# Performance work log

Measured on AMD Instinct MI355X. Metric: run time of the kernel, lower is better.

The kernel has to match this reference:

```python
"""Hybrid diffusion / flow-matching backbone: 2 trunk layers over latent tokens with a context prefix.

Layer 0 (even): bidirectional S5 state-space head groups + Conformer convolution head groups,
one combined input projection, outputs concatenated into one output projection.
Layer 1 (odd): multi-scale centred pooling mixer (PoolFormer style, 4 channel groups).
Every layer: squared-ReLU MLP. adaLN-style shift/scale/gate from SiLU(c) (latent) or SiLU(c_ctx) (context).

Inputs:  x (BATCH, SEQ, D_MODEL), c (BATCH, D_MODEL), ctx (BATCH, CTX_LEN, D_MODEL), c_ctx (D_MODEL,), parameters.
Output:  (BATCH, SEQ, D_MODEL) latent stream after the final RMSNorm.
"""
import math
import jax, jax.numpy as jnp
from jax import lax

D_MODEL = 1024
BATCH = 1
SEQ = 16384
DEPTH = 2

GRID_W = 64
CTX_LEN = 256
N_EVEN = (DEPTH + 1) // 2
N_ODD = DEPTH // 2
S5_WIDTH = D_MODEL // 2
S5_H = 16
S5_GROUPS = S5_WIDTH // S5_H
S5_P = 64
CONV_WIDTH = D_MODEL - S5_WIDTH
CONV_K = 31
IN_EVEN = S5_WIDTH + 2 * CONV_WIDTH
POOL_WINDOWS = (2, 4, 8, 16)
POOL_GROUPS = len(POOL_WINDOWS)
POOL_CH = D_MODEL // POOL_GROUPS
D_FF = 4 * D_MODEL
N_MOD = 6
EPS = 1e-6
DT_MIN = 1e-3
DT_MAX = 1e-1
LAMBDA_RE_MAX = -1e-4


def rms_norm(x, g):
    xf = x.astype(jnp.float32)
    y = xf * lax.rsqrt(jnp.mean(xf * xf, axis=-1, keepdims=True) + EPS)
    return (y * g.astype(jnp.float32)).astype(x.dtype)


def layer_norm(x, g, b):
    xf = x.astype(jnp.float32)
    xc = xf - jnp.mean(xf, axis=-1, keepdims=True)
    var = jnp.mean(xc * xc, axis=-1, keepdims=True)
    y = xc * lax.rsqrt(var + EPS) * g.astype(jnp.float32) + b.astype(jnp.float32)
    return y.astype(x.dtype)


def modulate(h, shift, scale):
    return h * (1 + scale[:, None]) + shift[:, None]


def ada_mod(cvec, w, b, dtype):
    m = jax.nn.silu(cvec.astype(jnp.float32)) @ w.astype(jnp.float32) + b.astype(jnp.float32)
    return jnp.split(m.astype(dtype), N_MOD, axis=-1)


def grid_pos_embed(rows, dtype):
    row = jnp.repeat(jnp.arange(rows, dtype=jnp.float32), GRID_W)
    col = jnp.tile(jnp.arange(GRID_W, dtype=jnp.float32), rows)
    quarter = D_MODEL // 4
    omega = 1.0 / (10000.0 ** (jnp.arange(quarter, dtype=jnp.float32) / quarter))
    def emb(pos):
        ang = pos[:, None] * omega[None, :]
        return jnp.concatenate([jnp.sin(ang), jnp.cos(ang)], axis=-1)
    return jnp.concatenate([emb(row), emb(col)], axis=-1).astype(dtype)


def s5_discretize(lam_re, lam_im, log_step, b_re, b_im, c_re, c_im):
    lam = lax.complex(jnp.minimum(lam_re.astype(jnp.float32), LAMBDA_RE_MAX), lam_im.astype(jnp.float32))
    dt = jnp.exp(log_step.astype(jnp.float32))[:, None]
    lam_bar = jnp.exp(lam * dt)
    b = lax.complex(b_re.astype(jnp.float32), b_im.astype(jnp.float32))
    b_bar = ((lam_bar - 1.0) / lam)[..., None] * b
    cm = lax.complex(c_re.astype(jnp.float32), c_im.astype(jnp.float32))
    return lam_bar, b_bar, cm


def _ssm_combine(left, right):
    a_l, b_l = left
    a_r, b_r = right
    return a_r * a_l, a_r * b_l + b_r


def s5_scan(ug, lam_bar, b_bar, cm, s0):
    bu = jnp.einsum('blgh,gph->blgp', ug.astype(jnp.complex64), b_bar)
    bu = bu.at[:, 0].add(lam_bar[None] * s0)
    a = jnp.broadcast_to(lam_bar, bu.shape)
    _, states = lax.associative_scan(_ssm_combine, (a, bu), axis=1)
    y = jnp.einsum('blgp,ghp->blgh', states, cm).real
    return y, states[:, -1]


def even_mixer(h, ep, s0_f, s0_b):
    (w_in, w_out, lam_re, lam_im, log_step, b_re, b_im, c_re, c_im,
     d_skip, w_glu, conv_w, conv_b, ln_g, ln_b) = ep
    bsz, length, _ = h.shape
    z = h @ w_in
    u = z[..., :S5_WIDTH]
    v = z[..., S5_WIDTH:S5_WIDTH + CONV_WIDTH]
    gt = z[..., S5_WIDTH + CONV_WIDTH:]
    uf = u.astype(jnp.float32)
    ug = uf.reshape(bsz, length, S5_GROUPS, S5_H)
    lb_f, bb_f, cm_f = s5_discretize(lam_re[0], lam_im[0], log_step[0], b_re[0], b_im[0], c_re[0], c_im[0])
    lb_b, bb_b, cm_b = s5_discretize(lam_re[1], lam_im[1], log_step[1], b_re[1], b_im[1], c_re[1], c_im[1])
    y_f, s_f = s5_scan(ug, lb_f, bb_f, cm_f, s0_f)
    y_b, s_b = s5_scan(jnp.flip(ug, axis=1), lb_b, bb_b, cm_b, s0_b)
    ya = (y_f + jnp.flip(y_b, axis=1)).reshape(bsz, length, S5_WIDTH) + d_skip.astype(jnp.float32) * uf
    ya = jax.nn.gelu(ya)
    ya = ya * jax.nn.sigmoid(ya @ w_glu.astype(jnp.float32))
    vb = v * jax.nn.sigmoid(gt)
    vb = lax.conv_general_dilated(vb, conv_w.astype(vb.dtype)[:, None, :], window_strides=(1,),
                                  padding=[(CONV_K // 2, CONV_K // 2)],
                                  dimension_numbers=('NWC', 'WIO', 'NWC'),
                                  feature_group_count=CONV_WIDTH) + conv_b
    vb = jax.nn.silu(layer_norm(vb, ln_g, ln_b))
    y = jnp.concatenate([ya.astype(h.dtype), vb], axis=-1) @ w_out
    return y, s_f, s_b


def centred_mean_minus_self(xg, win):
    bsz, length, ch = xg.shape
    left = win // 2
    right = win - 1 - left
    cs = jnp.concatenate([jnp.zeros((bsz, 1, ch), xg.dtype), jnp.cumsum(xg, axis=1)], axis=1)
    t = jnp.arange(length)
    lo = jnp.maximum(t - left, 0)
    hi = jnp.minimum(t + right, length - 1)
    s = jnp.take(cs, hi + 1, axis=1) - jnp.take(cs, lo, axis=1)
    cnt = (hi - lo + 1).astype(jnp.float32)[None, :, None]
    return s / cnt - xg


def pool_mixer(h, pool_w, pool_b, pool_scale):
    hf = h.astype(jnp.float32)
    outs = []
    for gi, win in enumerate(POOL_WINDOWS):
        hg = hf[..., gi * POOL_CH:(gi + 1) * POOL_CH]
        pg = centred_mean_minus_self(hg, win)
        outs.append(pg @ pool_w[gi].astype(jnp.float32) + pool_b[gi].astype(jnp.float32))
    y = jnp.concatenate(outs, axis=-1) * pool_scale.astype(jnp.float32)
    return y.astype(h.dtype)


def sq_relu_mlp(h, w1, w2):
    return jnp.square(jax.nn.relu(h @ w1)) @ w2


def setup_inputs(seed: int = 0) -> dict:
    key = jax.random.key(seed)
    ks = jax.random.split(key, 32)
    f32 = jnp.float32
    def nrm(k, shape, s):
        return jax.random.normal(k, shape, f32) * s
    n_idx = jnp.arange(S5_P, dtype=f32)
    return {
        'x': nrm(ks[0], (BATCH, SEQ, D_MODEL), 1.0),
        'c': nrm(ks[1], (BATCH, D_MODEL), 1.0),
        'ctx': nrm(ks[2], (BATCH, CTX_LEN, D_MODEL), 1.0),
        'c_ctx': nrm(ks[3], (D_MODEL,), 1.0),
        'w_ada': nrm(ks[4], (DEPTH, D_MODEL, N_MOD * D_MODEL), 0.5 * D_MODEL ** -0.5),
        'b_ada': nrm(ks[5], (DEPTH, N_MOD * D_MODEL), 0.02),
        'norm_mix_g': 1.0 + nrm(ks[6], (DEPTH, D_MODEL), 0.02),
        'norm_mlp_g': 1.0 + nrm(ks[7], (DEPTH, D_MODEL), 0.02),
        'w_in': nrm(ks[8], (N_EVEN, D_MODEL, IN_EVEN), D_MODEL ** -0.5),
        'w_out': nrm(ks[9], (N_EVEN, D_MODEL, D_MODEL), D_MODEL ** -0.5),
        's5_lam_re': -0.5 + nrm(ks[10], (N_EVEN, 2, S5_GROUPS, S5_P), 0.01),
        's5_lam_im': math.pi * n_idx + nrm(ks[11], (N_EVEN, 2, S5_GROUPS, S5_P), 0.01),
        's5_log_step': jax.random.uniform(ks[12], (N_EVEN, 2, S5_GROUPS), f32,
                                          minval=math.log(DT_MIN), maxval=math.log(DT_MAX)),
        's5_b_re': nrm(ks[13], (N_EVEN, 2, S5_GROUPS, S5_P, S5_H), (2 * S5_H) ** -0.5),
        's5_b_im': nrm(ks[14], (N_EVEN, 2, S5_GROUPS, S5_P, S5_H), (2 * S5_H) ** -0.5),
        's5_c_re': nrm(ks[15], (N_EVEN, 2, S5_GROUPS, S5_H, S5_P), S5_P ** -0.5),
        's5_c_im': nrm(ks[16], (N_EVEN, 2, S5_GROUPS, S5_H, S5_P), S5_P ** -0.5),
        's5_d': nrm(ks[17], (N_EVEN, S5_WIDTH), 0.5),
        's5_w_glu': nrm(ks[18], (N_EVEN, S5_WIDTH, S5_WIDTH), S5_WIDTH ** -0.5),
        'conv_w': nrm(ks[19], (N_EVEN, CONV_K, CONV_WIDTH), CONV_K ** -0.5),
        'conv_b': nrm(ks[20], (N_EVEN, CONV_WIDTH), 0.02),
        'conv_ln_g': 1.0 + nrm(ks[21], (N_EVEN, CONV_WIDTH), 0.02),
        'conv_ln_b': nrm(ks[22], (N_EVEN, CONV_WIDTH), 0.02),
        'pool_w': nrm(ks[23], (N_ODD, POOL_GROUPS, POOL_CH, POOL_CH), POOL_CH ** -0.5),
        'pool_b': nrm(ks[24], (N_ODD, POOL_GROUPS, POOL_CH), 0.02),
        'pool_scale': 1.0 + nrm(ks[25], (N_ODD, D_MODEL), 0.1),
        'mlp_w1': nrm(ks[26], (DEPTH, D_MODEL, D_FF), D_MODEL ** -0.5),
        'mlp_w2': nrm(ks[27], (DEPTH, D_FF, D_MODEL), D_FF ** -0.5),
        'final_g': 1.0 + nrm(ks[28], (D_MODEL,), 0.02),
    }


def reference(x, c, ctx, c_ctx, w_ada, b_ada, norm_mix_g, norm_mlp_g, w_in, w_out,
              s5_lam_re, s5_lam_im, s5_log_step, s5_b_re, s5_b_im, s5_c_re, s5_c_im,
              s5_d, s5_w_glu, conv_w, conv_b, conv_ln_g, conv_ln_b,
              pool_w, pool_b, pool_scale, mlp_w1, mlp_w2, final_g):
    bsz, length, _ = x.shape
    ROWS = length // GRID_W
    h = x + grid_pos_embed(ROWS, x.dtype)[None]
    hc = ctx
    for i in range(DEPTH):
        j = i // 2
        ctx_next = i < DEPTH - 1
        sh1, sc1, g1, sh2, sc2, g2 = ada_mod(c, w_ada[i], b_ada[i], h.dtype)
        n_x = modulate(rms_norm(h, norm_mix_g[i]), sh1, sc1)
        if i % 2 == 0 or ctx_next:
            csh1, csc1, cg1, csh2, csc2, cg2 = ada_mod(c_ctx[None], w_ada[i], b_ada[i], hc.dtype)
            n_c = modulate(rms_norm(hc, norm_mix_g[i]), csh1, csc1)
        if i % 2 == 0:
            ep = (w_in[j], w_out[j], s5_lam_re[j], s5_lam_im[j], s5_log_step[j],
                  s5_b_re[j], s5_b_im[j], s5_c_re[j], s5_c_im[j], s5_d[j], s5_w_glu[j],
                  conv_w[j], conv_b[j], conv_ln_g[j], conv_ln_b[j])
            zeros = jnp.zeros((hc.shape[0], S5_GROUPS, S5_P), jnp.complex64)
            y_c, s_f, s_b = even_mixer(n_c, ep, zeros, zeros)
            y_x, _, _ = even_mixer(n_x, ep, s_f, s_b)
        else:
            y_x = pool_mixer(n_x, pool_w[j], pool_b[j], pool_scale[j])
            if ctx_next:
                y_c = pool_mixer(n_c, pool_w[j], pool_b[j], pool_scale[j])
        h = h + g1[:, None] * y_x
        h = h + g2[:, None] * sq_relu_mlp(modulate(rms_norm(h, norm_mlp_g[i]), sh2, sc2), mlp_w1[i], mlp_w2[i])
        if ctx_next:
            hc = hc + cg1[:, None] * y_c
            hc = hc + cg2[:, None] * sq_relu_mlp(modulate(rms_norm(hc, norm_mlp_g[i]), csh2, csc2), mlp_w1[i], mlp_w2[i])
    return rms_norm(h, final_g)
```

## Files before the change

### kernel.hip

```cpp
#include <hip/hip_runtime.h>
#include <hip/hip_cooperative_groups.h>
#include <cstdio>
namespace cg = cooperative_groups;

#define LAS __attribute__((address_space(3)))
typedef unsigned short bf16_t;
typedef short bf16x8 __attribute__((ext_vector_type(8)));
typedef float f32x4 __attribute__((ext_vector_type(4)));
typedef float f32x2 __attribute__((ext_vector_type(2)));
typedef unsigned u32x4 __attribute__((ext_vector_type(4)));
typedef unsigned u32x2 __attribute__((ext_vector_type(2)));

constexpr int L = 16384, D = 1024, NCTX = 256, MROWS = L + NCTX, DFF = 4096;
constexpr int TCH = 32;
constexpr int NCH = L / TCH;
constexpr int UGR = 768, UGK = 768;
constexpr int NTHR = 512, NWAVES = 8;
constexpr int LDS_BYTES = 136 * 1024;
constexpr int XCD_BAR_WORDS_C = 3456;
constexpr int LDS_BARST_OFF = LDS_BYTES - 16;

constexpr size_t WS_WIN = 0;
constexpr size_t WS_WOUT = WS_WIN + (size_t)1536 * 1024 * 2;
constexpr size_t WS_WGLU = WS_WOUT + (size_t)1024 * 1024 * 2;
constexpr size_t WS_W1 = WS_WGLU + (size_t)512 * 512 * 2;
constexpr size_t WS_W2 = WS_W1 + (size_t)2 * 4096 * 1024 * 2;
constexpr size_t WS_WPOOL = WS_W2 + (size_t)2 * 4096 * 1024 * 2;
constexpr size_t WS_MOD = WS_WPOOL + (size_t)4 * 256 * 256 * 2;
constexpr size_t WS_PR = WS_MOD + (size_t)3 * 6144 * 4;
constexpr size_t WS_PC = WS_PR + (size_t)256 * 512 * 4;
constexpr size_t WS_LAMT = WS_PC + (size_t)64 * 512 * 4;
constexpr size_t WS_LPG = WS_LAMT + (size_t)64 * 64 * 8;
constexpr size_t WS_BBG = WS_LPG + (size_t)64 * 33 * 64 * 8;
constexpr size_t WS_KTG = WS_BBG + (size_t)64 * 64 * 16 * 8;
constexpr size_t WS_BAR = WS_KTG + (size_t)64 * 32 * 256 * 4;
constexpr size_t WS_BUFA = WS_BAR + (size_t)XCD_BAR_WORDS_C * 4;
constexpr size_t WS_SLOC = WS_BUFA + (size_t)MROWS * 1024 * 2;
constexpr size_t WS_BIG = WS_SLOC + (size_t)32 * UGR * 256 * 4;
constexpr size_t WS_HD = WS_BIG;
constexpr size_t WS_UG = WS_BIG;
constexpr size_t WS_ZVG = WS_UG + (size_t)32 * UGR * UGK * 2;
constexpr size_t WS_YA = WS_ZVG + (size_t)L * 1024 * 2;
constexpr size_t WS_MMAT = WS_YA + (size_t)L * 512 * 2;
constexpr size_t WS_HMAT = WS_MMAT + (size_t)32 * 512 * 768 * 2;
constexpr size_t WS_BIG_END_A = WS_HMAT + (size_t)32 * 256 * 512 * 2;
constexpr size_t WS_END = WS_BIG + (size_t)L * DFF * 2;
static_assert(WS_BIG_END_A <= WS_END, "alias region overflow");
static_assert(WS_END <= (size_t)256 * 1024 * 1024, "workspace too large");

__device__ __forceinline__ unsigned cvt_pk_bf16(float lo, float hi) { unsigned r; asm("v_cvt_pk_bf16_f32 %0, %1, %2" : "=v"(r) : "v"(lo), "v"(hi)); return r; }
__device__ __forceinline__ float bf_lo(unsigned w) { return __uint_as_float(w << 16); }
__device__ __forceinline__ float bf_hi(unsigned w) { return __uint_as_float(w & 0xffff0000u); }
__device__ __forceinline__ float wave_sum(float v) {
#pragma unroll
    for (int o = 1; o < 64; o <<= 1) v += __shfl_xor(v, o);
    return v;
}
__device__ __forceinline__ float sigmoidf_(float x) { return __builtin_amdgcn_rcpf(1.0f + __builtin_amdgcn_exp2f(-1.4426950408889634f * x)); }
__device__ __forceinline__ float gelu_tanh(float x) { const float z = 0.7978845608028654f * (x + 0.044715f * x * x * x); return x * __builtin_amdgcn_rcpf(1.0f + __builtin_amdgcn_exp2f(-2.8853900817779268f * z)); }

constexpr int BM = 256, BK = 64, HALF = 128, HTB = HALF * BK * 2, STAGE_BYTES = 8 * HTB, NXCD = 8, WGM = 8;
__device__ __forceinline__ int lds_byte(int r, int c) { const int st = (r >> 4) * 2 + (c >> 5), rr = r & 15, cc = c & 31, ob = rr * 64 + cc * 2; return st * 1024 + (ob ^ (((ob >> 9) & 1) << 5)); }
__device__ __forceinline__ void stage_rc(int b, int& R, int& C) { const int st = b / 1024, sb = b % 1024, swz = sb ^ (((sb >> 9) & 1) << 5); R = (st >> 1) * 16 + swz / 64; C = (st & 1) * 32 + (swz % 64) / 2; }
__device__ __forceinline__ int perm32(int rho) { const int n = rho >> 4, i = rho & 15; return 8 * (i >> 2) + 4 * n + (i & 3); }

struct Unit { int pm, pn, g; };
struct GemmD { const bf16_t* A; const bf16_t* Bt; int lda, ldb, K, pad; size_t sA, sB; };
struct Sched {
    int nM, nN, nB, G, c;
    __device__ __forceinline__ bool next(int i, Unit& u) const {
        const int per = nM * nN, nwg = per * nB;
        const long Lq = (long)i * G + c; if (Lq >= nwg) return false;
        if (nB == 1) {
            int wgid = (int)Lq; { const int q = nwg / NXCD, r = nwg % NXCD, xcd = wgid % NXCD, off = wgid / NXCD; wgid = (xcd < r ? xcd * (q + 1) : r * (q + 1) + (xcd - r) * q) + off; }
            const int nig = WGM * nN, gid = wgid / nig, fm = gid * WGM, gsz = (nM - fm) < WGM ? (nM - fm) : WGM;
            u.pm = fm + ((wgid % nig) % gsz); u.pn = (wgid % nig) / gsz; u.g = 0;
        } else { const int q = (int)Lq; u.g = q / per; const int r = q % per; u.pm = r / nN; u.pn = r % nN; }
        return true;
    }
};

template <class Epi>
__device__ __forceinline__ void gemm_phase(LAS unsigned char* lds, const GemmD g, const Sched& S, const Epi& E) {
    int tid = threadIdx.x; asm volatile("" : "+v"(tid));
    const int wid = __builtin_amdgcn_readfirstlane(tid >> 6), lane = tid & 63, wr = wid >> 2, wc = wid & 3, fr = lane & 15, fq = lane >> 4;
    int K = g.K; asm volatile("" : "+s"(K));
    const int nt = K / BK;
    unsigned voffA[2], voffB[2];
#pragma unroll
    for (int i = 0; i < 2; ++i) { int R, C; stage_rc(tid * 16 + i * 8192, R, C); const int Rb = Epi::PERM ? ((R & ~31) + perm32(R & 31)) : R;
        voffA[i] = (unsigned)(R * g.lda + C) * 2u; voffB[i] = (unsigned)(Rb * g.ldb + C) * 2u; }
    const size_t kstep = (size_t)(BK * 2);
    const size_t hstepA = (size_t)HALF * g.lda * 2, hstepB = (size_t)HALF * g.ldb * 2;
    const size_t tstepA = 2 * hstepA, tstepB = 2 * hstepB;
    const unsigned ldsw = (unsigned)wid * 1024u;
    const int aoff = lds_byte(wr * 64 + fr, fq * 8), boff = lds_byte(wc * 32 + fr, fq * 8);
#define PG8_SA(b, h) (((b) * 2 + (h)) * HTB)
#define PG8_SB(b, h) ((4 + (b) * 2 + (h)) * HTB)
#define PG8_STAGE(bufoff, gbase, voff) do { _Pragma("unroll") for (int _i = 0; _i < 2; ++_i) \
        __builtin_amdgcn_global_load_lds((const unsigned*)((const char*)(gbase) + (voff)[_i]), (LAS unsigned*)(lds + (bufoff) + ldsw + _i * 8192), 16, 0, 0); } while (0)
#define PG8_LDA(dst, b, h) do { _Pragma("unroll") for (int m = 0; m < 4; ++m) _Pragma("unroll") for (int k = 0; k < 2; ++k) dst[m][k] = *(const LAS bf16x8*)(lds + PG8_SA(b, h) + aoff + m * 2048 + k * 1024); } while (0)
#define PG8_LDB(dst, b, h) do { _Pragma("unroll") for (int n = 0; n < 2; ++n) _Pragma("unroll") for (int k = 0; k < 2; ++k) dst[n][k] = *(const LAS bf16x8*)(lds + PG8_SB(b, h) + boff + n * 2048 + k * 1024); } while (0)
#define PG8_MMA(ai, bj, At, Bt) do { __builtin_amdgcn_s_setprio(1); _Pragma("unroll") for (int m = 0; m < 4; ++m) _Pragma("unroll") for (int n = 0; n < 2; ++n) _Pragma("unroll") for (int k = 0; k < 2; ++k) \
        acc[ai][bj][m][n] = __builtin_amdgcn_mfma_f32_16x16x32_bf16(Bt[n][k], At[m][k], acc[ai][bj][m][n], 0, 0, 0); __builtin_amdgcn_s_setprio(0); } while (0)
#define PG8_WAIT_V(n) asm volatile("s_waitcnt vmcnt(" #n ")" ::: "memory")
#define PG8_WAIT_L(n) asm volatile("s_waitcnt lgkmcnt(" #n ")" ::: "memory")
#define PG8_BAR __builtin_amdgcn_s_barrier()
#define PG8_SCHED __builtin_amdgcn_sched_barrier(0)
    Unit cur, nxt; int ui = 0;
    if (!S.next(0, cur)) return;
    f32x4 acc[2][2][4][2];
#pragma unroll
    for (int a = 0; a < 2; ++a)
#pragma unroll
        for (int b = 0; b < 2; ++b)
#pragma unroll
            for (int m = 0; m < 4; ++m)
#pragma unroll
                for (int n = 0; n < 2; ++n) acc[a][b][m][n] = (f32x4){0.f, 0.f, 0.f, 0.f};
    bf16x8 At[4][2], B0[2][2], B1[2][2];
    const char* cA = (const char*)g.A + (size_t)cur.g * g.sA * 2 + (size_t)cur.pm * tstepA; const char* cB = (const char*)g.Bt + (size_t)cur.g * g.sB * 2 + (size_t)cur.pn * tstepB;
    PG8_STAGE(PG8_SB(0, 0), cB, voffB); PG8_STAGE(PG8_SA(0, 0), cA, voffA); PG8_STAGE(PG8_SB(0, 1), cB + hstepB, voffB); PG8_STAGE(PG8_SA(0, 1), cA + hstepA, voffA);
    if (wr == 1) PG8_BAR;
    PG8_WAIT_V(4); PG8_BAR;
    PG8_STAGE(PG8_SB(1, 0), cB + kstep, voffB); PG8_STAGE(PG8_SA(1, 0), cA + kstep, voffA); PG8_STAGE(PG8_SB(1, 1), cB + hstepB + kstep, voffB);
    PG8_WAIT_V(6); PG8_BAR;
    for (;;) {
        const bool has_next = S.next(ui + 1, nxt);
        const char* nA = has_next ? (const char*)g.A + (size_t)nxt.g * g.sA * 2 + (size_t)nxt.pm * tstepA : cA;
        const char* nB = has_next ? (const char*)g.Bt + (size_t)nxt.g * g.sB * 2 + (size_t)nxt.pn * tstepB : cB;
        for (int t = 0; t < nt; t += 2) {
            const bool last = (t == nt - 2);
            const char* a1 = cA + (size_t)(t + 1) * kstep;
            const char* a2 = last ? nA : cA + (size_t)(t + 2) * kstep; const char* b2 = last ? nB : cB + (size_t)(t + 2) * kstep;
            const char* a3 = a2 + kstep; const char* b3 = b2 + kstep;
            PG8_LDB(B0, 0, 0); PG8_SCHED; PG8_LDA(At, 0, 0); PG8_STAGE(PG8_SA(1, 1), a1 + hstepA, voffA);
            PG8_WAIT_L(8); PG8_BAR; PG8_WAIT_L(0); PG8_MMA(0, 0, At, B0); PG8_BAR; PG8_SCHED;
            PG8_LDB(B1, 0, 1); PG8_STAGE(PG8_SB(0, 0), b2, voffB);
            PG8_BAR; PG8_WAIT_L(0); PG8_MMA(0, 1, At, B1); PG8_BAR;
            PG8_LDA(At, 0, 1); PG8_STAGE(PG8_SA(0, 0), a2, voffA);
            PG8_BAR; PG8_WAIT_L(0); PG8_MMA(1, 0, At, B0); PG8_BAR; PG8_SCHED;
            PG8_STAGE(PG8_SB(0, 1), b2 + hstepB, voffB);
            PG8_WAIT_V(6); PG8_BAR; PG8_MMA(1, 1, At, B1); PG8_BAR;
            PG8_LDB(B0, 1, 0); PG8_SCHED; PG8_LDA(At, 1, 0); PG8_STAGE(PG8_SA(0, 1), a2 + hstepA, voffA);
            PG8_WAIT_L(8); PG8_BAR; PG8_WAIT_L(0); PG8_MMA(0, 0, At, B0); PG8_BAR; PG8_SCHED;
            PG8_LDB(B1, 1, 1); PG8_STAGE(PG8_SB(1, 0), b3, voffB);
            PG8_BAR; PG8_WAIT_L(0); PG8_MMA(0, 1, At, B1); PG8_BAR;
            PG8_LDA(At, 1, 1); PG8_STAGE(PG8_SA(1, 0), a3, voffA);
            PG8_BAR; PG8_WAIT_L(0); PG8_MMA(1, 0, At, B0); PG8_BAR; PG8_SCHED;
            PG8_STAGE(PG8_SB(1, 1), b3 + hstepB, voffB);
            PG8_WAIT_V(6); PG8_BAR; PG8_MMA(1, 1, At, B1); PG8_BAR;
        }
        E(acc, cur, wr, wc, fr, fq);
        if (!has_next) break;
#pragma unroll
        for (int a = 0; a < 2; ++a)
#pragma unroll
            for (int b = 0; b < 2; ++b)
#pragma unroll
                for (int m = 0; m < 4; ++m)
#pragma unroll
                    for (int n = 0; n < 2; ++n) acc[a][b][m][n] = (f32x4){0.f, 0.f, 0.f, 0.f};
        cur = nxt; cA = nA; cB = nB; ++ui;
    }
    PG8_WAIT_V(0);
    if (wr == 0) PG8_BAR;
    PG8_BAR;
#undef PG8_SA
#undef PG8_SB
#undef PG8_STAGE
#undef PG8_LDA
#undef PG8_LDB
#undef PG8_MMA
#undef PG8_WAIT_V
#undef PG8_WAIT_L
#undef PG8_BAR
#undef PG8_SCHED
}

#define EPI_ROWS_BEGIN  _Pragma("unroll") for (int ai = 0; ai < 2; ++ai) _Pragma("unroll") for (int m = 0; m < 4; ++m) { const int row = row0 + ai * HALF + m * 16;
#define EPI_ROWS_END asm volatile("" ::: "memory"); }
typedef const f32x4 (&AccRef)[2][2][4][2];

struct EpiWin {
    static constexpr bool PERM = true; bf16_t* UG; bf16_t* ZVG;
    __device__ __forceinline__ void operator()(AccRef acc, const Unit& u, int wr, int wc, int fr, int fq) const {
        const int row0 = u.pm * BM + wr * 64 + fr, colb = u.pn * BM + wc * 32 + 8 * fq;
        EPI_ROWS_BEGIN
#pragma unroll
            for (int bj = 0; bj < 2; ++bj) { const int col = colb + bj * HALF; const f32x4 v0 = acc[ai][bj][m][0], v1 = acc[ai][bj][m][1];
                u32x4 w; w.x = cvt_pk_bf16(v0[0], v0[1]); w.y = cvt_pk_bf16(v0[2], v0[3]); w.z = cvt_pk_bf16(v1[0], v1[1]); w.w = cvt_pk_bf16(v1[2], v1[3]);
                if (col < 512) { const int chunk = row >> 5, tau = row & 31, gg = col >> 4, h0 = col & 15;
                    *(u32x4*)(UG + ((size_t)(gg * UGR + chunk) * UGK + tau * 16 + h0)) = w; }
                else if (row < L) { *(u32x4*)(ZVG + (size_t)row * 1024 + (col - 512)) = w; } }
        EPI_ROWS_END
    }
};
struct EpiF32Store {
    static constexpr bool PERM = false; float* C; int ldc; size_t sC;
    __device__ __forceinline__ void operator()(AccRef acc, const Unit& u, int wr, int wc, int fr, int fq) const {
        const int row0 = u.pm * BM + wr * 64 + fr, col0 = u.pn * BM + wc * 32 + 4 * fq; float* Cb = C + (size_t)u.g * sC;
        EPI_ROWS_BEGIN
#pragma unroll
            for (int bj = 0; bj < 2; ++bj)
#pragma unroll
                for (int n = 0; n < 2; ++n) *(f32x4*)(Cb + (size_t)row * ldc + col0 + bj * HALF + n * 16) = acc[ai][bj][m][n];
        EPI_ROWS_END
    }
};
struct EpiY {
    static constexpr bool PERM = true; bf16_t* YA;
    __device__ __forceinline__ void operator()(AccRef acc, const Unit& u, int wr, int wc, int fr, int fq) const {
        const int row0 = u.pm * BM + wr * 64 + fr, colb = u.pn * BM + wc * 32 + 8 * fq;
        EPI_ROWS_BEGIN
#pragma unroll
            for (int bj = 0; bj < 2; ++bj) { const int col = colb + bj * HALF; const f32x4 v0 = acc[ai][bj][m][0], v1 = acc[ai][bj][m][1];
                u32x4 w; w.x = cvt_pk_bf16(gelu_tanh(v0[0]), gelu_tanh(v0[1])); w.y = cvt_pk_bf16(gelu_tanh(v0[2]), gelu_tanh(v0[3]));
                w.z = cvt_pk_bf16(gelu_tanh(v1[0]), gelu_tanh(v1[1])); w.w = cvt_pk_bf16(gelu_tanh(v1[2]), gelu_tanh(v1[3]));
                const int tau = col >> 4, h0 = col & 15; const size_t t = (size_t)row * TCH + tau;
                *(u32x4*)(YA + t * 512 + u.g * 16 + h0) = w; }
        EPI_ROWS_END
    }
};
struct EpiGlu {
    static constexpr bool PERM = true; const bf16_t* YA; bf16_t* A1;
    __device__ __forceinline__ void operator()(AccRef acc, const Unit& u, int wr, int wc, int fr, int fq) const {
        const int row0 = u.pm * BM + wr * 64 + fr, colb = u.pn * BM + wc * 32 + 8 * fq;
        EPI_ROWS_BEGIN
#pragma unroll
            for (int bj = 0; bj < 2; ++bj) { const int col = colb + bj * HALF; const f32x4 v0 = acc[ai][bj][m][0], v1 = acc[ai][bj][m][1];
                const u32x4 y = *(const u32x4*)(YA + (size_t)row * 512 + col);
                u32x4 w; w.x = cvt_pk_bf16(bf_lo(y.x) * sigmoidf_(v0[0]), bf_hi(y.x) * sigmoidf_(v0[1])); w.y = cvt_pk_bf16(bf_lo(y.y) * sigmoidf_(v0[2]), bf_hi(y.y) * sigmoidf_(v0[3]));
                w.z = cvt_pk_bf16(bf_lo(y.z) * sigmoidf_(v1[0]), bf_hi(y.z) * sigmoidf_(v1[1])); w.w = cvt_pk_bf16(bf_lo(y.w) * sigmoidf_(v1[2]), bf_hi(y.w) * sigmoidf_(v1[3]));
                *(u32x4*)(A1 + (size_t)row * 1024 + col) = w; }
        EPI_ROWS_END
    }
};
struct EpiWout {
    static constexpr bool PERM = false; const float* x; const float* PR; const float* PC; const float* g1; float* H;
    __device__ __forceinline__ void operator()(AccRef acc, const Unit& u, int wr, int wc, int fr, int fq) const {
        const int row0 = u.pm * BM + wr * 64 + fr, col0 = u.pn * BM + wc * 32 + 4 * fq;
        EPI_ROWS_BEGIN
#pragma unroll
            for (int bj = 0; bj < 2; ++bj)
#pragma unroll
                for (int n = 0; n < 2; ++n) { const int col = col0 + bj * HALF + n * 16;
                    const f32x4 xv = *(const f32x4*)(x + (size_t)row * D + col);
                    const f32x4 pv = col < 512 ? *(const f32x4*)(PR + (size_t)(row >> 6) * 512 + col) : *(const f32x4*)(PC + (size_t)(row & 63) * 512 + (col - 512));
                    const f32x4 gv = *(const f32x4*)(g1 + col);
                    *(f32x4*)(H + (size_t)row * D + col) = xv + pv + gv * acc[ai][bj][m][n]; }
        EPI_ROWS_END
    }
};
struct EpiMlp1 {
    static constexpr bool PERM = true; bf16_t* HD;
    __device__ __forceinline__ void operator()(AccRef acc, const Unit& u, int wr, int wc, int fr, int fq) const {
        const int row0 = u.pm * BM + wr * 64 + fr, colb = u.pn * BM + wc * 32 + 8 * fq;
        EPI_ROWS_BEGIN
#pragma unroll
            for (int bj = 0; bj < 2; ++bj) { const int col = colb + bj * HALF; f32x4 v0 = acc[ai][bj][m][0], v1 = acc[ai][bj][m][1];
#pragma unroll
                for (int j = 0; j < 4; ++j) { const float a = fmaxf(v0[j], 0.f), b = fmaxf(v1[j], 0.f); v0[j] = a * a; v1[j] = b * b; }
                u32x4 w; w.x = cvt_pk_bf16(v0[0], v0[1]); w.y = cvt_pk_bf16(v0[2], v0[3]); w.z = cvt_pk_bf16(v1[0], v1[1]); w.w = cvt_pk_bf16(v1[2], v1[3]);
                *(u32x4*)(HD + (size_t)row * DFF + col) = w; }
        EPI_ROWS_END
    }
};
struct EpiMlp2 {
    static constexpr bool PERM = false; const float* g2; float* H;
    __device__ __forceinline__ void operator()(AccRef acc, const Unit& u, int wr, int wc, int fr, int fq) const {
        const int row0 = u.pm * BM + wr * 64 + fr, col0 = u.pn * BM + wc * 32 + 4 * fq;
        EPI_ROWS_BEGIN
#pragma unroll
            for (int bj = 0; bj < 2; ++bj)
#pragma unroll
                for (int n = 0; n < 2; ++n) { const int col = col0 + bj * HALF + n * 16; float* hp = H + (size_t)row * D + col;
                    const f32x4 gv = *(const f32x4*)(g2 + col); *(f32x4*)hp = *(const f32x4*)hp + gv * acc[ai][bj][m][n]; }
        EPI_ROWS_END
    }
};
struct EpiPool {
    static constexpr bool PERM = false; const float* g1; const float* pb; const float* ps; float* H;
    __device__ __forceinline__ void operator()(AccRef acc, const Unit& u, int wr, int wc, int fr, int fq) const {
        const int row0 = u.pm * BM + wr * 64 + fr, col0 = u.g * 256 + wc * 32 + 4 * fq;
        EPI_ROWS_BEGIN
#pragma unroll
            for (int bj = 0; bj < 2; ++bj)
#pragma unroll
                for (int n = 0; n < 2; ++n) { const int col = col0 + bj * HALF + n * 16; float* hp = H + (size_t)row * D + col;
                    const f32x4 gv = *(const f32x4*)(g1 + col), bv = *(const f32x4*)(pb + col), sv = *(const f32x4*)(ps + col);
                    *(f32x4*)hp = *(const f32x4*)hp + gv * ((acc[ai][bj][m][n] + bv) * sv); }
        EPI_ROWS_END
    }
};


#define XB_TMO      128
#define XB_XCNT(j)  (256  + 64 * (j))
#define XB_XSUB(j)  (1280 + 64 * (j))
#define XB_XGEN(j)  (2304 + 64 * (j))
#define XB_TOP      3328
#define XB_TOPGEN   3392
#define XCD_BAR_WORDS 3456
#define XB_SPIN_CAP (1u << 22)
__device__ __forceinline__ unsigned xb_ld(unsigned* p)              { return __hip_atomic_load(p, __ATOMIC_RELAXED, __HIP_MEMORY_SCOPE_AGENT); }
__device__ __forceinline__ unsigned xb_add(unsigned* p, unsigned v) { return __hip_atomic_fetch_add(p, v, __ATOMIC_RELAXED, __HIP_MEMORY_SCOPE_AGENT); }
__device__ __forceinline__ unsigned xb_xcc_id() { return (unsigned)__builtin_amdgcn_s_getreg((3 << 11) | 20) & 0xFu; }
#define XB_SPIN(cond, bar) do { unsigned _sp = 0; while (cond) { __builtin_amdgcn_s_sleep(1); \
    if ((++_sp & 255u) == 0u) { if (xb_ld(&(bar)[XB_TMO])) break; if (_sp > XB_SPIN_CAP) { atomicAdd(&(bar)[XB_TMO], 1u); break; } } } } while (0)
struct XcdBarrier { unsigned* bar; unsigned x; volatile LAS unsigned* st; };
__device__ __forceinline__ XcdBarrier xcd_barrier_post(unsigned* bar, volatile LAS unsigned* st) {
    XcdBarrier b; b.bar = bar; b.x = (unsigned)__builtin_amdgcn_readfirstlane((int)xb_xcc_id()); b.st = st;
    if (threadIdx.x == 0) (void)xb_add(&bar[XB_XCNT(b.x)], 1u);
    return b;
}
__device__ __forceinline__ void xcd_barrier_complete(unsigned* bar, unsigned x, unsigned& nloc, unsigned& nx) {
    const unsigned G = gridDim.x * gridDim.y * gridDim.z;
    unsigned sum, cnt, mine, sp = 0u;
    for (;;) {
        sum = 0u; cnt = 0u; mine = 0u;
#pragma unroll
        for (unsigned j = 0; j < 16; ++j) { const unsigned c = xb_ld(&bar[XB_XCNT(j)]); sum += c; cnt += (c > 0u) ? 1u : 0u; mine = (j == x) ? c : mine; }
        if (sum == G) break;
        __builtin_amdgcn_s_sleep(1);
        if ((++sp & 255u) == 0u) { if (xb_ld(&bar[XB_TMO])) break; if (sp > XB_SPIN_CAP) { atomicAdd(&bar[XB_TMO], 1u); break; } }
    }
    nloc = mine > 0u ? mine : 1u; nx = cnt > 0u ? cnt : 1u;
}
__device__ __forceinline__ void xcd_barrier(const XcdBarrier& b) {
    asm volatile("s_waitcnt vmcnt(0)" ::: "memory");
    __syncthreads();
    if (threadIdx.x == 0) {
        unsigned* bar = b.bar; unsigned bx = b.x; asm volatile("" : "+s"(bar), "+s"(bx));
        __builtin_amdgcn_s_waitcnt(0);
        unsigned nloc = b.st[0], nx = b.st[1];
        if (nloc == 0u) { xcd_barrier_complete(bar, bx, nloc, nx); b.st[0] = nloc; b.st[1] = nx; }
        const unsigned old = xb_add(&bar[XB_XSUB(bx)], 1u);
        const unsigned gen = old / nloc;
        if (old + 1u == (gen + 1u) * nloc) {
            __builtin_amdgcn_fence(__ATOMIC_RELEASE, "agent");
            asm volatile("s_waitcnt vmcnt(0)" ::: "memory");
            const unsigned og = xb_add(&bar[XB_TOP], 1u);
            const unsigned tg = og / nx;
            if (og + 1u == (tg + 1u) * nx) xb_add(&bar[XB_TOPGEN], 1u);
            else XB_SPIN(xb_ld(&bar[XB_TOPGEN]) == tg, bar);
            __builtin_amdgcn_fence(__ATOMIC_ACQUIRE, "agent");
            xb_add(&bar[XB_XGEN(bx)], 1u);
            asm volatile("s_waitcnt vmcnt(0)" ::: "memory");
        } else {
            XB_SPIN(xb_ld(&bar[XB_XGEN(bx)]) == gen, bar);
            __builtin_amdgcn_fence(__ATOMIC_ACQUIRE, "agent");
            asm volatile("s_waitcnt vmcnt(0)" ::: "memory");
        }
    }
    __syncthreads();
}

struct Params {
    const float *x, *c, *ctx, *c_ctx, *w_ada, *b_ada, *norm_mix_g, *norm_mlp_g, *w_in, *w_out;
    const float *lam_re, *lam_im, *log_step, *b_re, *b_im, *c_re, *c_im, *s5_d, *w_glu, *conv_w, *conv_b, *ln_g, *ln_b;
    const float *pool_w, *pool_b, *pool_scale, *mlp_w1, *mlp_w2, *final_g;
    float* out; unsigned char* ws;
    int cg_sync, pad;
};

typedef const Params __attribute__((address_space(4))) CParams;

__device__ __forceinline__ void transpose_item(const float* W, int K, int N, bf16_t* WT, LAS float* scr, int item, int lane) {
    const int nblk = N / 32, kb = item / nblk, nb = item % nblk, k0 = 64 * kb, n0 = 32 * nb;
    float tv[32];
#pragma unroll
    for (int i = 0; i < 32; ++i) { const int kk = 2 * i + (lane >> 5); tv[i] = W[(size_t)(k0 + kk) * N + n0 + (lane & 31)]; }
#pragma unroll
    for (int i = 0; i < 32; ++i) { const int kk = 2 * i + (lane >> 5); scr[kk * 33 + (lane & 31)] = tv[i]; }
    asm volatile("s_waitcnt lgkmcnt(0)" ::: "memory");
    const int c = lane & 7;
#pragma unroll
    for (int j = 0; j < 4; ++j) { const int n = (lane >> 3) + 8 * j; const LAS float* s = scr + (8 * c) * 33 + n;
        u32x4 o; o.x = cvt_pk_bf16(s[0 * 33], s[1 * 33]); o.y = cvt_pk_bf16(s[2 * 33], s[3 * 33]); o.z = cvt_pk_bf16(s[4 * 33], s[5 * 33]); o.w = cvt_pk_bf16(s[6 * 33], s[7 * 33]);
        *(u32x4*)(WT + (size_t)(n0 + n) * K + k0 + 8 * c) = o; }
    asm volatile("s_waitcnt lgkmcnt(0)" ::: "memory");
}

__device__ __forceinline__ void ada_item(CParams& p, LAS unsigned char* lds, int it, int tid, int wave, int lane) {
    LAS float* sc = (LAS float*)lds; LAS float* scc = sc + 1024; LAS float* red = scc + 1024;
    const int l = it / 96, cb = it % 96;
    for (int k = tid; k < 1024; k += NTHR) { const float a = p.c[k], b = p.c_ctx[k]; sc[k] = a / (1.0f + __expf(-a)); scc[k] = b / (1.0f + __expf(-b)); }
    __syncthreads();
    const int col = cb * 64 + lane; const float* W = p.w_ada + (size_t)l * 1024 * 6144 + col;
    float a1 = 0.f, a2 = 0.f; const int k0 = wave * 128;
#pragma unroll 32
    for (int k = 0; k < 128; ++k) { const float w = W[(size_t)(k0 + k) * 6144]; a1 += sc[k0 + k] * w; a2 += scc[k0 + k] * w; }
    red[(wave * 64 + lane) * 2] = a1; red[(wave * 64 + lane) * 2 + 1] = a2;
    __syncthreads();
    if (wave == 0) { float s1 = 0.f, s2 = 0.f;
#pragma unroll
        for (int w = 0; w < 8; ++w) { s1 += red[(w * 64 + lane) * 2]; s2 += red[(w * 64 + lane) * 2 + 1]; }
        const float b = p.b_ada[l * 6144 + col]; float* MOD = (float*)(p.ws + WS_MOD);
        if (l == 0) { MOD[col] = s1 + b; MOD[6144 + col] = s2 + b; } else { MOD[2 * 6144 + col] = s1 + b; } }
    __syncthreads();
}


__device__ __forceinline__ void mlp_transposes(CParams& p, LAS unsigned char* lds, int first, int count, int slot, int nslots, int wave, int lane) {
    LAS float* scr = (LAS float*)(lds + wave * 8704);
    bf16_t* WT_1 = (bf16_t*)(p.ws + WS_W1); bf16_t* WT_2 = (bf16_t*)(p.ws + WS_W2);
    for (int it = first + slot; it < first + count; it += nslots) { const int blk = it >> 11, r = it & 2047, l = blk >> 1;
        if ((blk & 1) == 0) transpose_item(p.mlp_w1 + (size_t)l * 1024 * 4096, 1024, 4096, WT_1 + (size_t)l * 4096 * 1024, scr, r, lane);
        else transpose_item(p.mlp_w2 + (size_t)l * 4096 * 1024, 4096, 1024, WT_2 + (size_t)l * 1024 * 4096, scr, r, lane); }
}
constexpr int LPD = 34;
__device__ __forceinline__ void s5_part(CParams& p, LAS unsigned char* lds, int g, int j, int tid) {
    LAS f32x2* LP = (LAS f32x2*)lds;
    LAS f32x2* BB = LP + 64 * LPD;
    LAS f32x2* CM = BB + 64 * 16;
    const int dir = j >> 2, d0 = 8 * (j & 3);
    f32x2* LPG = (f32x2*)(p.ws + WS_LPG) + (size_t)(g * 2 + dir) * 33 * 64;
    f32x2* BBG = (f32x2*)(p.ws + WS_BBG) + (size_t)(g * 2 + dir) * 64 * 16;
    float* KTG = (float*)(p.ws + WS_KTG) + (size_t)(g * 2 + dir) * 32 * 256;
    const bool pub = (j & 3) == 0;
    const float dtf = __expf(p.log_step[dir * 32 + g]);
    for (int idx = tid; idx < 64 * 33; idx += NTHR) { const int pp = idx & 63, d = idx >> 6; const int gi = (dir * 32 + g) * 64 + pp;
        const float a = fminf(p.lam_re[gi], -1e-4f) * dtf, b = p.lam_im[gi] * dtf;
        float sn, cs; sincosf(b * (float)d, &sn, &cs); const float er = expf(a * (float)d);
        const f32x2 z = (f32x2){er * cs, er * sn}; LP[pp * LPD + d] = z;
        if (pub) { LPG[d * 64 + pp] = z; if (d == 32) ((f32x2*)(p.ws + WS_LAMT))[(g * 2 + dir) * 64 + pp] = z; } }
    for (int idx = tid; idx < 64 * 16; idx += NTHR) { const int pp = idx >> 4, h = idx & 15; const int gi = (dir * 32 + g) * 64 + pp;
        const float a = fminf(p.lam_re[gi], -1e-4f) * dtf, b = p.lam_im[gi] * dtf;
        float qr, qi;
        if (a * a + b * b < 0.0625f) { qr = 1.0f; qi = 0.0f;
#pragma unroll
            for (int n = 8; n >= 2; --n) { const float inv = 1.0f / (float)n; const float tr = (a * qr - b * qi) * inv, ti = (a * qi + b * qr) * inv; qr = 1.0f + tr; qi = ti; } }
        else { float sn, cs; sincosf(b, &sn, &cs); const float er = expf(a); const float xr = er * cs - 1.0f, xi = er * sn, den = 1.0f / (a * a + b * b);
            qr = (xr * a + xi * b) * den; qi = (xi * a - xr * b) * den; }
        const float cr = qr * dtf, ci = qi * dtf;
        const float br = p.b_re[(size_t)gi * 16 + h], bi = p.b_im[(size_t)gi * 16 + h];
        const f32x2 bb = (f32x2){cr * br - ci * bi, cr * bi + ci * br}; BB[pp * 16 + h] = bb; if (pub) BBG[pp * 16 + h] = bb; }
    for (int idx = tid; idx < 16 * 64; idx += NTHR) { const int h = idx / 64, pp = idx % 64;
        const size_t gi = ((size_t)(dir * 32 + g) * 16 + h) * 64 + pp;
        CM[h * 65 + pp] = (f32x2){p.c_re[gi], p.c_im[gi]}; }
    __syncthreads();
    { const int dq = tid >> 8, h = (tid >> 4) & 15, hp = tid & 15, db = d0 + 4 * dq;
      float kacc[4] = {0.f, 0.f, 0.f, 0.f};
      for (int pp = 0; pp < 64; ++pp) { const f32x2 cm = CM[h * 65 + pp], bb = BB[pp * 16 + hp];
          const float wr_ = cm.x * bb.x - cm.y * bb.y, wi_ = cm.x * bb.y + cm.y * bb.x;
          const LAS f32x2* lp = LP + pp * LPD + db;
#pragma unroll
          for (int i = 0; i < 4; ++i) { const f32x2 z = lp[i]; kacc[i] += wr_ * z.x - wi_ * z.y; } }
#pragma unroll
      for (int i = 0; i < 4; ++i) KTG[(db + i) * 256 + h * 16 + hp] = kacc[i]; }
    __syncthreads();
}
__device__ __forceinline__ void s5_assemble(CParams& p, int o) {
    const int g = o >> 16, r = o & 65535;
    const f32x2* LPGg = (const f32x2*)(p.ws + WS_LPG) + (size_t)g * 2 * 33 * 64;
    const f32x2* BBGg = (const f32x2*)(p.ws + WS_BBG) + (size_t)g * 2 * 64 * 16;
    const float* KTGg = (const float*)(p.ws + WS_KTG) + (size_t)g * 2 * 32 * 256;
    float v[8]; bf16_t* dst;
    if (r < 512 * 96) { const int n = r / 96, k8 = r % 96, tau = n >> 4, h = n & 15;
        dst = (bf16_t*)(p.ws + WS_MMAT) + (size_t)g * 512 * 768 + (size_t)n * 768 + k8 * 8;
        if (k8 < 64) { const int sg = k8 >> 1, hb = (k8 & 1) * 8;
            f32x4 a0 = (f32x4){0.f, 0.f, 0.f, 0.f}, a1 = a0;
            if (sg <= tau) { const float* kp = KTGg + ((0 * 32 + (tau - sg)) * 16 + h) * 16 + hb; a0 += *(const f32x4*)kp; a1 += *(const f32x4*)(kp + 4); }
            if (sg >= tau) { const float* kp = KTGg + ((1 * 32 + (sg - tau)) * 16 + h) * 16 + hb; a0 += *(const f32x4*)kp; a1 += *(const f32x4*)(kp + 4); }
#pragma unroll
            for (int j = 0; j < 4; ++j) { v[j] = a0[j]; v[4 + j] = a1[j]; }
            if (sg == tau) { const float dsk = p.s5_d[g * 16 + h];
#pragma unroll
                for (int j = 0; j < 8; ++j) if (hb + j == h) v[j] += dsk; }
        } else { const int q = (k8 - 64) * 8, dir = q >> 7, ri = (q >> 6) & 1, pb = q & 63; const int e = dir == 0 ? (tau + 1) : (TCH - tau);
            const size_t ci = ((size_t)(dir * 32 + g) * 16 + h) * 64 + pb;
            const f32x2* zp = LPGg + (dir * 33 + e) * 64 + pb;
#pragma unroll
            for (int j = 0; j < 8; ++j) { const float cr = p.c_re[ci + j], cim = p.c_im[ci + j]; const f32x2 z = zp[j];
                v[j] = ri == 0 ? (cr * z.x - cim * z.y) : -(cr * z.y + cim * z.x); } }
    } else { const int r2 = r - 512 * 96, n = r2 >> 6, k8 = r2 & 63;
        const int dir = n >> 7, ri = (n >> 6) & 1, pp = n & 63, tau = k8 >> 1, hb = (k8 & 1) * 8;
        dst = (bf16_t*)(p.ws + WS_HMAT) + (size_t)g * 256 * 512 + (size_t)n * 512 + k8 * 8;
        const int e = dir == 0 ? (TCH - 1 - tau) : tau; const f32x2 z = LPGg[(dir * 33 + e) * 64 + pp];
        const f32x2* bp = BBGg + (dir * 64 + pp) * 16 + hb;
#pragma unroll
        for (int j = 0; j < 8; ++j) { const f32x2 bb = bp[j]; v[j] = ri == 0 ? (z.x * bb.x - z.y * bb.y) : (z.x * bb.y + z.y * bb.x); } }
    u32x4 ov; ov.x = cvt_pk_bf16(v[0], v[1]); ov.y = cvt_pk_bf16(v[2], v[3]); ov.z = cvt_pk_bf16(v[4], v[5]); ov.w = cvt_pk_bf16(v[6], v[7]);
    *(u32x4*)dst = ov;
}

__device__ __forceinline__ void norm_store(const f32x4 (&v)[4], const float* gvec, const float* shift, const float* scale, bf16_t* orow, int lane) {
    float s = 0.f;
#pragma unroll
    for (int j = 0; j < 4; ++j) s += (v[j].x * v[j].x + v[j].y * v[j].y) + (v[j].z * v[j].z + v[j].w * v[j].w);
    const float rstd = rsqrtf(wave_sum(s) * (1.0f / D) + 1e-6f);
#pragma unroll
    for (int j = 0; j < 4; ++j) { const int c = 4 * lane + 256 * j;
        const f32x4 gv = *(const f32x4*)(gvec + c), sh = *(const f32x4*)(shift + c), sc = *(const f32x4*)(scale + c);
        const f32x4 y = (v[j] * rstd * gv) * (1.0f + sc) + sh;
        u32x2 w; w.x = cvt_pk_bf16(y.x, y.y); w.y = cvt_pk_bf16(y.z, y.w); *(u32x2*)(orow + c) = w; }
}

#ifndef PH_MASK
#define PH_MASK 0xffffffffu
#endif
#define PH(k) ((PH_MASK >> (k)) & 1u)
#ifndef REP_MASK
#define REP_MASK 0u
#endif
#ifndef EXTRA_SYNCS
#define EXTRA_SYNCS 0
#endif
#define REP(k) ((int)((REP_MASK >> (k)) & 1u) + 1)
__global__ void __launch_bounds__(NTHR, 2) fwd_megakernel(Params p) {
    extern __shared__ __attribute__((aligned(16))) unsigned char lds_raw[];
    LAS unsigned char* lds = (LAS unsigned char*)lds_raw;
    cg::grid_group grid = cg::this_grid();
    const int G = gridDim.x, bid = blockIdx.x, NGW = G * NWAVES;
#define PHASE_IDS int tid = threadIdx.x; asm volatile("" : "+v"(tid)); const int lane = tid & 63, wave = __builtin_amdgcn_readfirstlane(tid >> 6), gw = bid * NWAVES + wave; (void)lane; (void)gw; \
    CParams* pp_ = (CParams*)__builtin_amdgcn_kernarg_segment_ptr(); asm volatile("" : "+s"(pp_)); CParams& p = *pp_; unsigned char* ws = p.ws; \
    bf16_t* WT_in = (bf16_t*)(ws + WS_WIN); bf16_t* WT_out = (bf16_t*)(ws + WS_WOUT); bf16_t* WT_glu = (bf16_t*)(ws + WS_WGLU); bf16_t* WT_1 = (bf16_t*)(ws + WS_W1); bf16_t* WT_2 = (bf16_t*)(ws + WS_W2); bf16_t* WT_pool = (bf16_t*)(ws + WS_WPOOL); float* MOD = (float*)(ws + WS_MOD); float* PR = (float*)(ws + WS_PR); float* PC = (float*)(ws + WS_PC); bf16_t* BUFA = (bf16_t*)(ws + WS_BUFA); float* SLOC = (float*)(ws + WS_SLOC); bf16_t* HD = (bf16_t*)(ws + WS_HD); bf16_t* UG = (bf16_t*)(ws + WS_UG); bf16_t* ZVG = (bf16_t*)(ws + WS_ZVG); bf16_t* YA = (bf16_t*)(ws + WS_YA); bf16_t* MMAT = (bf16_t*)(ws + WS_MMAT); bf16_t* HMAT = (bf16_t*)(ws + WS_HMAT); float* H = p.out; \
    (void)WT_in; (void)WT_out; (void)WT_glu; (void)WT_1; (void)WT_2; (void)WT_pool; (void)MOD; (void)PR; (void)PC; (void)BUFA; (void)SLOC; (void)HD; (void)UG; (void)ZVG; (void)YA; (void)MMAT; (void)HMAT; (void)H;
    unsigned char* ws = p.ws;
    Sched S; S.G = G; S.c = bid;
    unsigned* BAR = (unsigned*)(ws + WS_BAR);
    if (threadIdx.x < 4) ((LAS unsigned*)(lds + LDS_BARST_OFF))[threadIdx.x] = 0u;
    __syncthreads();
    XcdBarrier xbar = xcd_barrier_post(BAR, (volatile LAS unsigned*)(lds + LDS_BARST_OFF));
#define GRID_BAR() xcd_barrier(xbar)

#if PH(0)
    for (int rep_ = 0; rep_ < REP(0); ++rep_) { if (rep_) GRID_BAR(); PHASE_IDS
    for (int it = bid; it < 32; it += G) ada_item(p, lds, it, tid, wave, lane);
    for (int it = bid; it < 256; it += G) s5_part(p, lds, it >> 3, it & 7, tid);
    {
        LAS float* scr = (LAS float*)(lds + wave * 8704);
        constexpr int I_IN = 16 * 48, I_OUT = 16 * 32, I_GLU = 8 * 16, I_1 = 16 * 128, I_2 = 64 * 32, I_P = 4 * 8;
        constexpr int NIT = I_IN + I_OUT + I_GLU + 4 * I_P; (void)I_1; (void)I_2;
        for (int it = gw; it < NIT; it += NGW) { int r = it;
            if (r < I_IN) { transpose_item(p.w_in, 1024, 1536, WT_in, scr, r, lane); continue; } r -= I_IN;
            if (r < I_OUT) { transpose_item(p.w_out, 1024, 1024, WT_out, scr, r, lane); continue; } r -= I_OUT;
            if (r < I_GLU) { transpose_item(p.w_glu, 512, 512, WT_glu, scr, r, lane); continue; } r -= I_GLU;
            { const int gi = r / I_P; transpose_item(p.pool_w + (size_t)gi * 256 * 256, 256, 256, WT_pool + (size_t)gi * 256 * 256, scr, r % I_P, lane); } }
        for (int idx = bid * NTHR + tid; idx < 320 * 512; idx += G * NTHR) { const int pos = idx / 512, cidx = idx % 512, k = cidx & 255;
            const float omega = 1.0f / powf(10000.0f, (float)k / 256.0f); const float posf = pos < 256 ? (float)pos : (float)(pos - 256);
            const float ang = posf * omega; const float v = cidx < 256 ? sinf(ang) : cosf(ang);
            if (pos < 256) PR[pos * 512 + cidx] = v; else PC[(pos - 256) * 512 + cidx] = v; }
    }
    }
#endif
    if (p.cg_sync) grid.sync(); else GRID_BAR();

#if PH(1)
    for (int rep_ = 0; rep_ < REP(1); ++rep_) { if (rep_) GRID_BAR(); PHASE_IDS
    for (int rowb = gw; rowb < MROWS; rowb += 4 * NGW) {
        f32x4 v[4][4];
#pragma unroll
        for (int r = 0; r < 4; ++r) { const int row = rowb + r * NGW;
            if (row < L) { const f32x4* xr = (const f32x4*)(p.x + (size_t)row * D) + lane;
#pragma unroll
                for (int j = 0; j < 4; ++j) v[r][j] = xr[64 * j]; }
            else if (row < MROWS) { const f32x4* xr = (const f32x4*)(p.ctx + (size_t)(row - L) * D) + lane;
#pragma unroll
                for (int j = 0; j < 4; ++j) v[r][j] = xr[64 * j]; } }
#pragma unroll
        for (int r = 0; r < 4; ++r) { const int row = rowb + r * NGW;
            if (row < L) {
#pragma unroll
                for (int j = 0; j < 4; ++j) { const f32x4 pv = j < 2 ? *((const f32x4*)(PR + (size_t)(row >> 6) * 512 + j * 256) + lane) : *((const f32x4*)(PC + (size_t)(row & 63) * 512 + (j - 2) * 256) + lane);
                    v[r][j] += pv; }
                norm_store(v[r], p.norm_mix_g, MOD + 0 * 1024, MOD + 1 * 1024, BUFA + (size_t)row * D, lane); }
            else if (row < MROWS) norm_store(v[r], p.norm_mix_g, MOD + 6144 + 0 * 1024, MOD + 6144 + 1 * 1024, BUFA + (size_t)row * D, lane); }
    }
    }
#endif
    GRID_BAR();

#if PH(2)
    for (int rep_ = 0; rep_ < REP(2); ++rep_) { if (rep_) GRID_BAR(); PHASE_IDS
    { GemmD g{}; g.A = BUFA; g.Bt = WT_in; g.lda = 1024; g.ldb = 1024; g.K = 1024; g.sA = 0; g.sB = 0;
      S.nM = MROWS / 256; S.nN = 6; S.nB = 1; EpiWin E; E.UG = UG; E.ZVG = ZVG; gemm_phase(lds, g, S, E); }
    { int fi = (MROWS / 256) * 6 - G; if (fi < 0 || fi >= G) fi = 0;
      if (bid >= fi) for (int o = (bid - fi) * NTHR + tid; o < 32 * 65536; o += (G - fi) * NTHR) s5_assemble(p, o); }
    }
#endif
    GRID_BAR();

#if PH(3)
    for (int rep_ = 0; rep_ < REP(3); ++rep_) { if (rep_) GRID_BAR(); PHASE_IDS
    { GemmD g{}; g.A = UG; g.Bt = HMAT; g.lda = UGK; g.ldb = 512; g.K = 512; g.sA = (size_t)UGR * UGK; g.sB = (size_t)256 * 512;
      S.nM = 3; S.nN = 1; S.nB = 32; EpiF32Store E; E.C = SLOC; E.ldc = 256; E.sC = (size_t)UGR * 256; for (int grep_ = 0; grep_ < REP(14); ++grep_) { gemm_phase(lds, g, S, E); __syncthreads(); } }
    __syncthreads();
    for (int crep_ = 0; crep_ < REP(13); ++crep_) {   PHASE_IDS
        LAS bf16_t* vbs = (LAS bf16_t*)lds;
        LAS float* outs = (LAS float*)(lds + 62 * 512 * 2);
        const float* cw = p.conv_w;
        for (int it = (G == 256) ? bid : (bid + 160) % G; it < L / 32; it += (G == 256) ? (bid < 96 ? L : 160) : G) { const int t0 = it * 32;
            { u32x4 vv[8], gg[8];
#pragma unroll
              for (int k = 0; k < 8; ++k) { const int idx = tid + k * NTHR, r = idx >> 6, c8 = idx & 63; int t = t0 - 15 + r; t = t < 0 ? 0 : (t > L - 1 ? L - 1 : t);
                  if (idx < 62 * 64) { vv[k] = *(const u32x4*)(ZVG + (size_t)t * 1024 + c8 * 8); gg[k] = *(const u32x4*)(ZVG + (size_t)t * 1024 + 512 + c8 * 8); } }
#pragma unroll
              for (int k = 0; k < 8; ++k) { const int idx = tid + k * NTHR, r = idx >> 6, c8 = idx & 63; const int t = t0 - 15 + r;
                  if (idx < 62 * 64) { u32x4 o = (u32x4){0u, 0u, 0u, 0u};
                      if (t >= 0 && t < L) {
                          o.x = cvt_pk_bf16(bf_lo(vv[k].x) * sigmoidf_(bf_lo(gg[k].x)), bf_hi(vv[k].x) * sigmoidf_(bf_hi(gg[k].x)));
                          o.y = cvt_pk_bf16(bf_lo(vv[k].y) * sigmoidf_(bf_lo(gg[k].y)), bf_hi(vv[k].y) * sigmoidf_(bf_hi(gg[k].y)));
                          o.z = cvt_pk_bf16(bf_lo(vv[k].z) * sigmoidf_(bf_lo(gg[k].z)), bf_hi(vv[k].z) * sigmoidf_(bf_hi(gg[k].z)));
                          o.w = cvt_pk_bf16(bf_lo(vv[k].w) * sigmoidf_(bf_lo(gg[k].w)), bf_hi(vv[k].w) * sigmoidf_(bf_hi(gg[k].w))); }
                      *(LAS u32x4*)(vbs + r * 512 + c8 * 8) = o; } } }
            __syncthreads();
            { const int cp = tid & 255, th = tid >> 8;
              f32x2 a2[16];
#pragma unroll
              for (int o = 0; o < 16; ++o) a2[o] = (f32x2){0.f, 0.f};
              f32x2 wv[31];
              const float* cwp = cw + 2 * cp; asm volatile("" : "+v"(cwp));
#pragma unroll
              for (int k = 0; k < 31; ++k) wv[k] = *(const f32x2*)(cwp + k * 512);
#pragma unroll
              for (int j = 0; j < 46; ++j) { const unsigned xw = *(const LAS unsigned*)(vbs + (th * 16 + j) * 512 + 2 * cp); const f32x2 x2 = (f32x2){bf_lo(xw), bf_hi(xw)};
#pragma unroll
                  for (int o = 0; o < 16; ++o) { const int k = j - o; if (k >= 0 && k <= 30) a2[o] = __builtin_elementwise_fma(wv[k], x2, a2[o]); } }
              const f32x2 cb = *(const f32x2*)(p.conv_b + 2 * cp);
#pragma unroll
              for (int o = 0; o < 16; ++o) *(LAS f32x2*)(outs + (th * 16 + o) * 512 + 2 * cp) = a2[o] + cb; }
            __syncthreads();
#pragma unroll
            for (int q = 0; q < 4; ++q) { const int to = wave * 4 + q;
                const f32x4 y0 = *(const LAS f32x4*)(outs + to * 512 + lane * 8), y1 = *(const LAS f32x4*)(outs + to * 512 + lane * 8 + 4);
                const float mean = wave_sum((y0.x + y0.y) + (y0.z + y0.w) + (y1.x + y1.y) + (y1.z + y1.w)) * (1.0f / 512.0f);
                const f32x4 d0 = y0 - mean, d1 = y1 - mean;
                const float var = wave_sum((d0.x * d0.x + d0.y * d0.y) + (d0.z * d0.z + d0.w * d0.w) + (d1.x * d1.x + d1.y * d1.y) + (d1.z * d1.z + d1.w * d1.w)) * (1.0f / 512.0f);
                const float rstd = rsqrtf(var + 1e-6f);
                const f32x4 g0 = *(const f32x4*)(p.ln_g + lane * 8), g1 = *(const f32x4*)(p.ln_g + lane * 8 + 4), b0 = *(const f32x4*)(p.ln_b + lane * 8), b1 = *(const f32x4*)(p.ln_b + lane * 8 + 4);
                f32x4 z0 = d0 * rstd * g0 + b0, z1 = d1 * rstd * g1 + b1;
#pragma unroll
                for (int j = 0; j < 4; ++j) { z0[j] = z0[j] * sigmoidf_(z0[j]); z1[j] = z1[j] * sigmoidf_(z1[j]); }
                u32x4 w; w.x = cvt_pk_bf16(z0.x, z0.y); w.y = cvt_pk_bf16(z0.z, z0.w); w.z = cvt_pk_bf16(z1.x, z1.y); w.w = cvt_pk_bf16(z1.z, z1.w);
                *(u32x4*)(BUFA + (size_t)(t0 + to) * 1024 + 512 + lane * 8) = w; }
            __syncthreads();
        }
    }
    }
#endif
    GRID_BAR();

#if PH(4)
    for (int rep_ = 0; rep_ < REP(4); ++rep_) { if (rep_) GRID_BAR(); PHASE_IDS
    if (bid >= 64 && G > 64) { for (int i2 = bid - 64; i2 < 160; i2 += G - 64) ada_item(p, lds, i2 < 64 ? 32 + i2 : 32 + i2, tid, wave, lane); }
    else if (G <= 64) { for (int i2 = bid; i2 < 160; i2 += G) ada_item(p, lds, 32 + i2, tid, wave, lane); }
    if (bid >= 64 && G > 64) mlp_transposes(p, lds, 0, 3072, (bid - 64) * NWAVES + wave, (G - 64) * NWAVES, wave, lane);
    else if (G <= 64) mlp_transposes(p, lds, 0, 3072, gw, NGW, wave, lane);
    for (int it = bid; it < 64; it += G) { const int g = it >> 1, dir = it & 1;
        LAS f32x2* EX = (LAS f32x2*)lds;
        const f32x2 lam = ((const f32x2*)(ws + WS_LAMT))[(g * 2 + dir) * 64 + lane];
        float pr = lam.x, pi = lam.y;
#pragma unroll
        for (int q = 0; q < 6; ++q) { const float nr = pr * pr - pi * pi, ni = 2.0f * pr * pi; pr = nr; pi = ni; }
        const float* sl = SLOC + (size_t)g * UGR * 256 + dir * 128 + lane;
        bf16_t* ug = UG + (size_t)g * UGR * UGK + 512 + dir * 128 + lane;
        const long sstp = dir == 0 ? 256 : -256, ustp = dir == 0 ? UGK : -UGK; const int ch0 = dir == 0 ? wave * 64 : NCH - 1 - wave * 64;
        float sr = 0.f, si = 0.f;
        if (wave == 0) {
            float cr[8], ci[8];
#pragma unroll
            for (int q = 0; q < 8; ++q) { const int ch = dir == 0 ? NCH + q : NCH + 7 - q; cr[q] = sl[(size_t)ch * 256]; ci[q] = sl[(size_t)ch * 256 + 64]; }
#pragma unroll
            for (int q = 0; q < 8; ++q) { const float nr = lam.x * sr - lam.y * si + cr[q], ni = lam.x * si + lam.y * sr + ci[q]; sr = nr; si = ni; } }
        float ir = sr, ii = si;
        { const float* sp = sl + (size_t)ch0 * 256;
#pragma unroll 1
          for (int jb = 0; jb < 4; ++jb) { float br[16], bi[16];
#pragma unroll
              for (int j = 0; j < 16; ++j) { br[j] = sp[(long)j * sstp]; bi[j] = sp[(long)j * sstp + 64]; }
#pragma unroll
              for (int j = 0; j < 16; ++j) { const float nr = lam.x * sr - lam.y * si + br[j], ni = lam.x * si + lam.y * sr + bi[j]; sr = nr; si = ni; }
              sp += 16 * sstp; } }
        EX[wave * 64 + lane] = (f32x2){sr, si};
        __syncthreads();
        if (wave > 0) { f32x2 f = EX[lane];
            for (int j = 1; j < wave; ++j) { const f32x2 e = EX[j * 64 + lane]; const float nr = pr * f.x - pi * f.y + e.x, ni = pr * f.y + pi * f.x + e.y; f.x = nr; f.y = ni; }
            ir = f.x; ii = f.y; }
        sr = ir; si = ii;
        { const float* sp = sl + (size_t)ch0 * 256; bf16_t* up = ug + (size_t)ch0 * UGK;
#pragma unroll 1
          for (int jb = 0; jb < 4; ++jb) { float br[16], bi[16];
#pragma unroll
              for (int j = 0; j < 16; ++j) { br[j] = sp[(long)j * sstp]; bi[j] = sp[(long)j * sstp + 64]; }
#pragma unroll
              for (int j = 0; j < 16; ++j) { const unsigned w = cvt_pk_bf16(sr, si);
                  up[(long)j * ustp] = (bf16_t)(w & 0xffffu); up[(long)j * ustp + 64] = (bf16_t)(w >> 16);
                  const float nr = lam.x * sr - lam.y * si + br[j], ni = lam.x * si + lam.y * sr + bi[j]; sr = nr; si = ni; }
              sp += 16 * sstp; up += 16 * ustp; } }
        __syncthreads();
    }
    }
#endif
    GRID_BAR();

#if PH(5)
    for (int rep_ = 0; rep_ < REP(5); ++rep_) { if (rep_) GRID_BAR(); PHASE_IDS
    { GemmD g{}; g.A = UG; g.Bt = MMAT; g.lda = UGK; g.ldb = 768; g.K = 768; g.sA = (size_t)UGR * UGK; g.sB = (size_t)512 * 768;
      S.nM = 2; S.nN = 2; S.nB = 32; EpiY E; E.YA = YA; gemm_phase(lds, g, S, E); }
    if (bid >= 128 && G > 128) mlp_transposes(p, lds, 3072, 3072, (bid - 128) * NWAVES + wave, (G - 128) * NWAVES, wave, lane);
    else if (G <= 128) { __syncthreads(); mlp_transposes(p, lds, 3072, 3072, gw, NGW, wave, lane); }
    }
#endif
    GRID_BAR();

#if PH(6)
    for (int rep_ = 0; rep_ < REP(6); ++rep_) { if (rep_) GRID_BAR(); PHASE_IDS
    { GemmD g{}; g.A = YA; g.Bt = WT_glu; g.lda = 512; g.ldb = 512; g.K = 512; g.sA = 0; g.sB = 0;
      S.nM = L / 256; S.nN = 2; S.nB = 1; EpiGlu E; E.YA = YA; E.A1 = BUFA; gemm_phase(lds, g, S, E); }
    if (bid >= 128 && G > 128) mlp_transposes(p, lds, 6144, 2048, (bid - 128) * NWAVES + wave, (G - 128) * NWAVES, wave, lane);
    else if (G <= 128) { __syncthreads(); mlp_transposes(p, lds, 6144, 2048, gw, NGW, wave, lane); }
    }
#endif
    GRID_BAR();

#if PH(7)
    for (int rep_ = 0; rep_ < REP(7); ++rep_) { if (rep_) GRID_BAR(); PHASE_IDS
    { GemmD g{}; g.A = BUFA; g.Bt = WT_out; g.lda = 1024; g.ldb = 1024; g.K = 1024; g.sA = 0; g.sB = 0;
      S.nM = L / 256; S.nN = 4; S.nB = 1; EpiWout E; E.x = p.x; E.PR = PR; E.PC = PC; E.g1 = MOD + 2 * 1024; E.H = H; gemm_phase(lds, g, S, E); }
    }
#endif
    GRID_BAR();

#define mod (MOD + (layer == 0 ? 0 : 2 * 6144))
    { constexpr int layer = 0;
#if PH(10)
    for (int rep_ = 0; rep_ < REP(10); ++rep_) { if (rep_) GRID_BAR(); PHASE_IDS
        for (int rowb = gw; rowb < L; rowb += 4 * NGW) { f32x4 v[4][4];
#pragma unroll
            for (int r = 0; r < 4; ++r) { const int row = rowb + r * NGW; if (row < L) { const f32x4* hr = (const f32x4*)(H + (size_t)row * D) + lane;
#pragma unroll
                for (int j = 0; j < 4; ++j) v[r][j] = hr[64 * j]; } }
#pragma unroll
            for (int r = 0; r < 4; ++r) { const int row = rowb + r * NGW; if (row < L) norm_store(v[r], p.norm_mlp_g + layer * D, mod + 3 * 1024, mod + 4 * 1024, BUFA + (size_t)row * D, lane); } }
    }
#endif
        GRID_BAR();
#if PH(11)
    for (int rep_ = 0; rep_ < REP(11); ++rep_) { if (rep_) GRID_BAR(); PHASE_IDS
        { GemmD g{}; g.A = BUFA; g.Bt = WT_1 + (size_t)layer * 4096 * 1024; g.lda = 1024; g.ldb = 1024; g.K = 1024; g.sA = 0; g.sB = 0;
          S.nM = L / 256; S.nN = 16; S.nB = 1; EpiMlp1 E; E.HD = HD; gemm_phase(lds, g, S, E); }
    }
#endif
        GRID_BAR();
#if PH(12)
    for (int rep_ = 0; rep_ < REP(12); ++rep_) { if (rep_) GRID_BAR(); PHASE_IDS
        { GemmD g{}; g.A = HD; g.Bt = WT_2 + (size_t)layer * 1024 * 4096; g.lda = 4096; g.ldb = 4096; g.K = 4096; g.sA = 0; g.sB = 0;
          S.nM = L / 256; S.nN = 4; S.nB = 1; EpiMlp2 E; E.g2 = mod + 5 * 1024; E.H = H; gemm_phase(lds, g, S, E); }
    }
#endif
        GRID_BAR();
    }
    { constexpr int layer = 1;
#if PH(8)
    for (int rep_ = 0; rep_ < REP(8); ++rep_) { if (rep_) GRID_BAR(); PHASE_IDS
            LAS bf16_t* ns = (LAS bf16_t*)lds;
            for (int it = bid; it < L / 32; it += G) { const int t0 = it * 32;
                for (int rb = wave; rb < 47; rb += 3 * NWAVES) { f32x4 v[3][4];
#pragma unroll
                    for (int q = 0; q < 3; ++q) { const int r = rb + q * NWAVES; int t = t0 - 8 + r; t = t < 0 ? 0 : (t > L - 1 ? L - 1 : t);
                        if (r < 47) { const f32x4* hr = (const f32x4*)(H + (size_t)t * D) + lane;
#pragma unroll
                            for (int j = 0; j < 4; ++j) v[q][j] = hr[64 * j]; } }
#pragma unroll
                    for (int q = 0; q < 3; ++q) { const int r = rb + q * NWAVES; const int t = t0 - 8 + r;
                        if (r < 47) {
                            if (t >= 0 && t < L) { float s = 0.f;
#pragma unroll
                                for (int j = 0; j < 4; ++j) s += (v[q][j].x * v[q][j].x + v[q][j].y * v[q][j].y) + (v[q][j].z * v[q][j].z + v[q][j].w * v[q][j].w);
                                const float rstd = rsqrtf(wave_sum(s) * (1.0f / D) + 1e-6f);
#pragma unroll
                                for (int j = 0; j < 4; ++j) { const int c = 4 * lane + 256 * j;
                                    const f32x4 gv = *(const f32x4*)(p.norm_mix_g + D + c), sh = *(const f32x4*)(mod + c), sc = *(const f32x4*)(mod + 1024 + c);
                                    const f32x4 y = (v[q][j] * rstd * gv) * (1.0f + sc) + sh;
                                    u32x2 w; w.x = cvt_pk_bf16(y.x, y.y); w.y = cvt_pk_bf16(y.z, y.w); *(LAS u32x2*)(ns + r * 1024 + c) = w; }
                            } else {
#pragma unroll
                                for (int j = 0; j < 4; ++j) *(LAS u32x2*)(ns + r * 1024 + 4 * lane + 256 * j) = (u32x2){0u, 0u}; } } } }
                __syncthreads();
                { const int gi = tid >> 7, win = 2 << gi, left = win >> 1, right = win - 1 - left;
                  float s0 = 0.f, s1 = 0.f;
                  for (int r = 8 - left; r <= 8 + right; ++r) { const unsigned w = *(const LAS unsigned*)(ns + r * 1024 + 2 * tid); s0 += bf_lo(w); s1 += bf_hi(w); }
                  for (int to = 0; to < 32; ++to) { const int t = t0 + to;
                      if (to > 0) { const unsigned wn = *(const LAS unsigned*)(ns + (to + 8 + right) * 1024 + 2 * tid), wo = *(const LAS unsigned*)(ns + (to + 7 - left) * 1024 + 2 * tid);
                          s0 += bf_lo(wn) - bf_lo(wo); s1 += bf_hi(wn) - bf_hi(wo); }
                      const unsigned ws_ = *(const LAS unsigned*)(ns + (to + 8) * 1024 + 2 * tid);
                      const int lo = max(t - left, 0), hi = min(t + right, L - 1); const float inv = 1.0f / (float)(hi - lo + 1);
                      *(unsigned*)(BUFA + (size_t)t * 1024 + 2 * tid) = cvt_pk_bf16(s0 * inv - bf_lo(ws_), s1 * inv - bf_hi(ws_)); } }
                __syncthreads();
            }
    }
#endif
            GRID_BAR();
#if PH(9)
    for (int rep_ = 0; rep_ < REP(9); ++rep_) { if (rep_) GRID_BAR(); PHASE_IDS
            { GemmD g{}; g.A = BUFA; g.Bt = WT_pool; g.lda = 1024; g.ldb = 256; g.K = 256; g.sA = 256; g.sB = (size_t)256 * 256;
              S.nM = L / 256; S.nN = 1; S.nB = 4; EpiPool E; E.g1 = mod + 2 * 1024; E.pb = p.pool_b; E.ps = p.pool_scale; E.H = H; gemm_phase(lds, g, S, E); }
    }
#endif
            GRID_BAR();
#if PH(10)
    for (int rep_ = 0; rep_ < REP(10); ++rep_) { if (rep_) GRID_BAR(); PHASE_IDS
        for (int rowb = gw; rowb < L; rowb += 4 * NGW) { f32x4 v[4][4];
#pragma unroll
            for (int r = 0; r < 4; ++r) { const int row = rowb + r * NGW; if (row < L) { const f32x4* hr = (const f32x4*)(H + (size_t)row * D) + lane;
#pragma unroll
                for (int j = 0; j < 4; ++j) v[r][j] = hr[64 * j]; } }
#pragma unroll
            for (int r = 0; r < 4; ++r) { const int row = rowb + r * NGW; if (row < L) norm_store(v[r], p.norm_mlp_g + layer * D, mod + 3 * 1024, mod + 4 * 1024, BUFA + (size_t)row * D, lane); } }
    }
#endif
        GRID_BAR();
#if PH(11)
    for (int rep_ = 0; rep_ < REP(11); ++rep_) { if (rep_) GRID_BAR(); PHASE_IDS
        { GemmD g{}; g.A = BUFA; g.Bt = WT_1 + (size_t)layer * 4096 * 1024; g.lda = 1024; g.ldb = 1024; g.K = 1024; g.sA = 0; g.sB = 0;
          S.nM = L / 256; S.nN = 16; S.nB = 1; EpiMlp1 E; E.HD = HD; gemm_phase(lds, g, S, E); }
    }
#endif
        GRID_BAR();
#if PH(12)
    for (int rep_ = 0; rep_ < REP(12); ++rep_) { if (rep_) GRID_BAR(); PHASE_IDS
        { GemmD g{}; g.A = HD; g.Bt = WT_2 + (size_t)layer * 1024 * 4096; g.lda = 4096; g.ldb = 4096; g.K = 4096; g.sA = 0; g.sB = 0;
          S.nM = L / 256; S.nN = 4; S.nB = 1; EpiMlp2 E; E.g2 = mod + 5 * 1024; E.H = H; gemm_phase(lds, g, S, E); }
    }
#endif
        GRID_BAR();
    }

    for (int es_ = 0; es_ < EXTRA_SYNCS; ++es_) GRID_BAR();
    { PHASE_IDS
    for (int rowb = gw; rowb < L; rowb += 4 * NGW) { f32x4 v[4][4];
#pragma unroll
        for (int r = 0; r < 4; ++r) { const int row = rowb + r * NGW; if (row < L) { const f32x4* hr = (const f32x4*)(H + (size_t)row * D) + lane;
#pragma unroll
            for (int j = 0; j < 4; ++j) v[r][j] = hr[64 * j]; } }
#pragma unroll
        for (int r = 0; r < 4; ++r) { const int row = rowb + r * NGW; if (row < L) { f32x4* hr = (f32x4*)(H + (size_t)row * D) + lane; float s = 0.f;
#pragma unroll
            for (int j = 0; j < 4; ++j) s += (v[r][j].x * v[r][j].x + v[r][j].y * v[r][j].y) + (v[r][j].z * v[r][j].z + v[r][j].w * v[r][j].w);
            const float rstd = rsqrtf(wave_sum(s) * (1.0f / D) + 1e-6f);
#pragma unroll
            for (int j = 0; j < 4; ++j) { const f32x4 gv = *((const f32x4*)p.final_g + lane + 64 * j); hr[64 * j] = v[r][j] * rstd * gv; } } } }
    }
}

extern "C" void kernel_launch(void* const* d_in, const int* in_sizes, int n_in, void* d_out, int out_size, void* d_ws, size_t ws_size, hipStream_t stream) {
    static int grid_blocks = 0;
    if (grid_blocks == 0) {
        int dev = 0, cus = 0, per_cu = 0;
        if (hipGetDevice(&dev) != hipSuccess || hipDeviceGetAttribute(&cus, hipDeviceAttributeMultiprocessorCount, dev) != hipSuccess) { fprintf(stderr, "kernel_launch: device query failed\n"); grid_blocks = -1; return; }
        if (hipFuncSetAttribute((const void*)fwd_megakernel, hipFuncAttributeMaxDynamicSharedMemorySize, LDS_BYTES) != hipSuccess) { fprintf(stderr, "kernel_launch: hipFuncSetAttribute failed\n"); grid_blocks = -1; return; }
        if (hipOccupancyMaxActiveBlocksPerMultiprocessor(&per_cu, (const void*)fwd_megakernel, NTHR, LDS_BYTES) != hipSuccess || per_cu < 1) { fprintf(stderr, "kernel_launch: occupancy query says %d blocks per CU\n", per_cu); (void)hipGetLastError(); }
        if (ws_size < WS_END || n_in != 29 || out_size != L * D) { fprintf(stderr, "kernel_launch: unexpected sizes (ws %zu need %zu, n_in %d, out %d)\n", ws_size, (size_t)WS_END, n_in, out_size); grid_blocks = -1; return; }
        grid_blocks = cus;
    }
    if (grid_blocks < 0) return;
    Params p{};
    const float** f = (const float**)&p;
    for (int i = 0; i < 29; ++i) f[i] = (const float*)d_in[i];
    p.out = (float*)d_out; p.ws = (unsigned char*)d_ws; p.cg_sync = 0; p.pad = 0;
    if (hipMemsetAsync((unsigned char*)d_ws + WS_BAR, 0, (size_t)XCD_BAR_WORDS_C * 4, stream) != hipSuccess) { fprintf(stderr, "kernel_launch: hipMemsetAsync of the barrier words failed\n"); return; }
    void* args[] = {&p};
    hipError_t e = hipLaunchCooperativeKernel((const void*)fwd_megakernel, dim3(grid_blocks), dim3(NTHR), args, LDS_BYTES, stream);
    if (e != hipSuccess) fprintf(stderr, "cooperative launch failed: %s (grid %d)\n", hipGetErrorString(e), grid_blocks);
}
```

Baseline: 1.043 ms.

## Fold MLP pre-norm into residual epilogues and into pre-scaled W1 weights

```diff
diff --git a/kernel.hip b/kernel.hip
--- a/kernel.hip
+++ b/kernel.hip
@@ -33,10 +33,16 @@
 constexpr size_t WS_LPG = WS_LAMT + (size_t)64 * 64 * 8;
 constexpr size_t WS_BBG = WS_LPG + (size_t)64 * 33 * 64 * 8;
 constexpr size_t WS_KTG = WS_BBG + (size_t)64 * 64 * 16 * 8;
-constexpr size_t WS_BAR = WS_KTG + (size_t)64 * 32 * 256 * 4;
+constexpr size_t WS_SS = WS_KTG + (size_t)64 * 32 * 256 * 4;
+constexpr size_t WS_B1 = WS_SS + (size_t)2 * L * 4;
+constexpr size_t WS_ACC_BYTES = (size_t)2 * L * 4 + (size_t)2 * DFF * 4;
+constexpr size_t WS_SSP = WS_SS + WS_ACC_BYTES;
+constexpr size_t WS_BAR = WS_SSP + (size_t)2 * L * 16 * 4;
 constexpr size_t WS_BUFA = WS_BAR + (size_t)XCD_BAR_WORDS_C * 4;
 constexpr size_t WS_SLOC = WS_BUFA + (size_t)MROWS * 1024 * 2;
-constexpr size_t WS_BIG = WS_SLOC + (size_t)32 * UGR * 256 * 4;
+constexpr size_t WS_HB = WS_SLOC;
+constexpr size_t WS_BIG = WS_SLOC + (size_t)L * 1024 * 2;
+static_assert((size_t)32 * UGR * 256 * 4 <= (size_t)L * 1024 * 2, "SLOC must fit in the HB slot");
 constexpr size_t WS_HD = WS_BIG;
 constexpr size_t WS_UG = WS_BIG;
 constexpr size_t WS_ZVG = WS_UG + (size_t)32 * UGR * UGK * 2;
@@ -180,6 +186,7 @@
 
 #define EPI_ROWS_BEGIN  _Pragma("unroll") for (int ai = 0; ai < 2; ++ai) _Pragma("unroll") for (int m = 0; m < 4; ++m) { const int row = row0 + ai * HALF + m * 16;
 #define EPI_ROWS_END asm volatile("" ::: "memory"); }
+#define EPI_ROWS_END2 if (m & 1) asm volatile("" ::: "memory"); }
 typedef const f32x4 (&AccRef)[2][2][4][2];
 
 struct EpiWin {
@@ -237,28 +244,41 @@
     }
 };
 struct EpiWout {
-    static constexpr bool PERM = false; const float* x; const float* PR; const float* PC; const float* g1; float* H;
-    __device__ __forceinline__ void operator()(AccRef acc, const Unit& u, int wr, int wc, int fr, int fq) const {
-        const int row0 = u.pm * BM + wr * 64 + fr, col0 = u.pn * BM + wc * 32 + 4 * fq;
-        EPI_ROWS_BEGIN
-#pragma unroll
-            for (int bj = 0; bj < 2; ++bj)
-#pragma unroll
-                for (int n = 0; n < 2; ++n) { const int col = col0 + bj * HALF + n * 16;
-                    const f32x4 xv = *(const f32x4*)(x + (size_t)row * D + col);
-                    const f32x4 pv = col < 512 ? *(const f32x4*)(PR + (size_t)(row >> 6) * 512 + col) : *(const f32x4*)(PC + (size_t)(row & 63) * 512 + (col - 512));
-                    const f32x4 gv = *(const f32x4*)(g1 + col);
-                    *(f32x4*)(H + (size_t)row * D + col) = xv + pv + gv * acc[ai][bj][m][n]; }
-        EPI_ROWS_END
-    }
-};
-struct EpiMlp1 {
-    static constexpr bool PERM = true; bf16_t* HD;
+    static constexpr bool PERM = true; const float* x; const float* PR; const float* PC; const float* g1; float* H; bf16_t* HB; float* SSP;
     __device__ __forceinline__ void operator()(AccRef acc, const Unit& u, int wr, int wc, int fr, int fq) const {
         const int row0 = u.pm * BM + wr * 64 + fr, colb = u.pn * BM + wc * 32 + 8 * fq;
-        EPI_ROWS_BEGIN
-#pragma unroll
-            for (int bj = 0; bj < 2; ++bj) { const int col = colb + bj * HALF; f32x4 v0 = acc[ai][bj][m][0], v1 = acc[ai][bj][m][1];
+        f32x4 gq[2][2];
+#pragma unroll
+        for (int bj = 0; bj < 2; ++bj) { gq[bj][0] = *(const f32x4*)(g1 + colb + bj * HALF); gq[bj][1] = *(const f32x4*)(g1 + colb + bj * HALF + 4); }
+        EPI_ROWS_BEGIN float ssq = 0.f;
+#pragma unroll
+            for (int bj = 0; bj < 2; ++bj) { const int col = colb + bj * HALF;
+                const float* xp = x + (size_t)row * D + col; const float* pp = col < 512 ? PR + (size_t)(row >> 6) * 512 + col : PC + (size_t)(row & 63) * 512 + (col - 512);
+                const f32x4 h0 = *(const f32x4*)xp + *(const f32x4*)pp + gq[bj][0] * acc[ai][bj][m][0];
+                const f32x4 h1 = *(const f32x4*)(xp + 4) + *(const f32x4*)(pp + 4) + gq[bj][1] * acc[ai][bj][m][1];
+                float* hp = H + (size_t)row * D + col; *(f32x4*)hp = h0; *(f32x4*)(hp + 4) = h1;
+                u32x4 hb; hb.x = cvt_pk_bf16(h0[0], h0[1]); hb.y = cvt_pk_bf16(h0[2], h0[3]); hb.z = cvt_pk_bf16(h1[0], h1[1]); hb.w = cvt_pk_bf16(h1[2], h1[3]);
+                *(u32x4*)(HB + (size_t)row * D + col) = hb;
+                ssq += ((h0[0] * h0[0] + h0[1] * h0[1]) + (h0[2] * h0[2] + h0[3] * h0[3])) + ((h1[0] * h1[0] + h1[1] * h1[1]) + (h1[2] * h1[2] + h1[3] * h1[3])); }
+            ssq += __shfl_xor(ssq, 16); ssq += __shfl_xor(ssq, 32);
+            if (fq == 0) SSP[(size_t)row * 16 + u.pn * 4 + wc] = ssq;
+        EPI_ROWS_END2
+    }
+};
+struct EpiMlp1 {
+    static constexpr bool PERM = true; bf16_t* HD; const float* SS; const float* B1;
+    __device__ __forceinline__ void operator()(AccRef acc, const Unit& u, int wr, int wc, int fr, int fq) const {
+        const int row0 = u.pm * BM + wr * 64 + fr, colb = u.pn * BM + wc * 32 + 8 * fq;
+        f32x4 cb[2][2]; float rs[8];
+#pragma unroll
+        for (int bj = 0; bj < 2; ++bj) { cb[bj][0] = *(const f32x4*)(B1 + colb + bj * HALF); cb[bj][1] = *(const f32x4*)(B1 + colb + bj * HALF + 4); }
+#pragma unroll
+        for (int q = 0; q < 8; ++q) { const int row = row0 + (q >> 2) * HALF + (q & 3) * 16; const f32x4* sp = (const f32x4*)(SS + (size_t)row * 16);
+            const f32x4 sq = (sp[0] + sp[1]) + (sp[2] + sp[3]); rs[q] = rsqrtf(((sq[0] + sq[1]) + (sq[2] + sq[3])) * (1.0f / D) + 1e-6f); }
+        EPI_ROWS_BEGIN const float rsr = rs[ai * 4 + m];
+#pragma unroll
+            for (int bj = 0; bj < 2; ++bj) { const int col = colb + bj * HALF;
+                f32x4 v0 = acc[ai][bj][m][0] * rsr + cb[bj][0], v1 = acc[ai][bj][m][1] * rsr + cb[bj][1];
 #pragma unroll
                 for (int j = 0; j < 4; ++j) { const float a = fmaxf(v0[j], 0.f), b = fmaxf(v1[j], 0.f); v0[j] = a * a; v1[j] = b * b; }
                 u32x4 w; w.x = cvt_pk_bf16(v0[0], v0[1]); w.y = cvt_pk_bf16(v0[2], v0[3]); w.z = cvt_pk_bf16(v1[0], v1[1]); w.w = cvt_pk_bf16(v1[2], v1[3]);
@@ -267,33 +287,43 @@
     }
 };
 struct EpiMlp2 {
-    static constexpr bool PERM = false; const float* g2; float* H;
+    static constexpr bool PERM = true; const float* g2; float* H;
     __device__ __forceinline__ void operator()(AccRef acc, const Unit& u, int wr, int wc, int fr, int fq) const {
-        const int row0 = u.pm * BM + wr * 64 + fr, col0 = u.pn * BM + wc * 32 + 4 * fq;
+        const int row0 = u.pm * BM + wr * 64 + fr, colb = u.pn * BM + wc * 32 + 8 * fq;
+        f32x4 gq[2][2];
+#pragma unroll
+        for (int bj = 0; bj < 2; ++bj) { gq[bj][0] = *(const f32x4*)(g2 + colb + bj * HALF); gq[bj][1] = *(const f32x4*)(g2 + colb + bj * HALF + 4); }
         EPI_ROWS_BEGIN
 #pragma unroll
-            for (int bj = 0; bj < 2; ++bj)
-#pragma unroll
-                for (int n = 0; n < 2; ++n) { const int col = col0 + bj * HALF + n * 16; float* hp = H + (size_t)row * D + col;
-                    const f32x4 gv = *(const f32x4*)(g2 + col); *(f32x4*)hp = *(const f32x4*)hp + gv * acc[ai][bj][m][n]; }
-        EPI_ROWS_END
+            for (int bj = 0; bj < 2; ++bj) { const int col = colb + bj * HALF; float* hp = H + (size_t)row * D + col;
+                *(f32x4*)hp = *(const f32x4*)hp + gq[bj][0] * acc[ai][bj][m][0];
+                *(f32x4*)(hp + 4) = *(const f32x4*)(hp + 4) + gq[bj][1] * acc[ai][bj][m][1]; }
+        EPI_ROWS_END2
     }
 };
 struct EpiPool {
-    static constexpr bool PERM = false; const float* g1; const float* pb; const float* ps; float* H;
+    static constexpr bool PERM = true; const float* g1; const float* pb; const float* ps; float* H; bf16_t* HB; float* SSP;
     __device__ __forceinline__ void operator()(AccRef acc, const Unit& u, int wr, int wc, int fr, int fq) const {
-        const int row0 = u.pm * BM + wr * 64 + fr, col0 = u.g * 256 + wc * 32 + 4 * fq;
-        EPI_ROWS_BEGIN
-#pragma unroll
-            for (int bj = 0; bj < 2; ++bj)
-#pragma unroll
-                for (int n = 0; n < 2; ++n) { const int col = col0 + bj * HALF + n * 16; float* hp = H + (size_t)row * D + col;
-                    const f32x4 gv = *(const f32x4*)(g1 + col), bv = *(const f32x4*)(pb + col), sv = *(const f32x4*)(ps + col);
-                    *(f32x4*)hp = *(const f32x4*)hp + gv * ((acc[ai][bj][m][n] + bv) * sv); }
-        EPI_ROWS_END
-    }
-};
-
+        const int row0 = u.pm * BM + wr * 64 + fr, colb = u.g * 256 + wc * 32 + 8 * fq;
+        f32x4 gs[2][2], gb[2][2];
+#pragma unroll
+        for (int bj = 0; bj < 2; ++bj)
+#pragma unroll
+            for (int q = 0; q < 2; ++q) { const int c = colb + bj * HALF + 4 * q; const f32x4 g = *(const f32x4*)(g1 + c), sc = *(const f32x4*)(ps + c); gs[bj][q] = g * sc; gb[bj][q] = gs[bj][q] * *(const f32x4*)(pb + c); }
+        EPI_ROWS_BEGIN float ssq = 0.f;
+#pragma unroll
+            for (int bj = 0; bj < 2; ++bj) { const int col = colb + bj * HALF; float* hp = H + (size_t)row * D + col;
+                const f32x4 h0 = *(const f32x4*)hp + (gs[bj][0] * acc[ai][bj][m][0] + gb[bj][0]);
+                const f32x4 h1 = *(const f32x4*)(hp + 4) + (gs[bj][1] * acc[ai][bj][m][1] + gb[bj][1]);
+                *(f32x4*)hp = h0; *(f32x4*)(hp + 4) = h1;
+                u32x4 hb; hb.x = cvt_pk_bf16(h0[0], h0[1]); hb.y = cvt_pk_bf16(h0[2], h0[3]); hb.z = cvt_pk_bf16(h1[0], h1[1]); hb.w = cvt_pk_bf16(h1[2], h1[3]);
+                *(u32x4*)(HB + (size_t)row * D + col) = hb;
+                ssq += ((h0[0] * h0[0] + h0[1] * h0[1]) + (h0[2] * h0[2] + h0[3] * h0[3])) + ((h1[0] * h1[0] + h1[1] * h1[1]) + (h1[2] * h1[2] + h1[3] * h1[3])); }
+            ssq += __shfl_xor(ssq, 16); ssq += __shfl_xor(ssq, 32);
+            if (fq == 0) SSP[(size_t)row * 16 + u.g * 4 + wc] = ssq;
+        EPI_ROWS_END2
+    }
+};
 
 #define XB_TMO      128
 #define XB_XCNT(j)  (256  + 64 * (j))
@@ -366,11 +396,20 @@
 
 typedef const Params __attribute__((address_space(4))) CParams;
 
-__device__ __forceinline__ void transpose_item(const float* W, int K, int N, bf16_t* WT, LAS float* scr, int item, int lane) {
+__device__ __forceinline__ void transpose_item(const float* W, int K, int N, bf16_t* WT, LAS float* scr, int item, int lane, const float* gsg = nullptr, const float* gss = nullptr, const float* shv = nullptr, float* bias = nullptr) {
     const int nblk = N / 32, kb = item / nblk, nb = item % nblk, k0 = 64 * kb, n0 = 32 * nb;
     float tv[32];
 #pragma unroll
     for (int i = 0; i < 32; ++i) { const int kk = 2 * i + (lane >> 5); tv[i] = W[(size_t)(k0 + kk) * N + n0 + (lane & 31)]; }
+    if (gsg) { float bsum = 0.f;
+        const int gsl = __float_as_int(gsg[k0 + lane] * (1.0f + gss[k0 + lane])), shl = __float_as_int(shv[k0 + lane]);
+#pragma unroll
+        for (int i = 0; i < 32; ++i) { const bool odd = lane >= 32;
+            const float gk = __int_as_float(odd ? __builtin_amdgcn_readlane(gsl, 2 * i + 1) : __builtin_amdgcn_readlane(gsl, 2 * i));
+            const float sk = __int_as_float(odd ? __builtin_amdgcn_readlane(shl, 2 * i + 1) : __builtin_amdgcn_readlane(shl, 2 * i));
+            bsum += sk * tv[i]; tv[i] *= gk; }
+        bsum += __shfl_xor(bsum, 32);
+        if (lane < 32) atomicAdd(bias + n0 + lane, bsum); }
 #pragma unroll
     for (int i = 0; i < 32; ++i) { const int kk = 2 * i + (lane >> 5); scr[kk * 33 + (lane & 31)] = tv[i]; }
     asm volatile("s_waitcnt lgkmcnt(0)" ::: "memory");
@@ -404,11 +443,13 @@
 
 __device__ __forceinline__ void mlp_transposes(CParams& p, LAS unsigned char* lds, int first, int count, int slot, int nslots, int wave, int lane) {
     LAS float* scr = (LAS float*)(lds + wave * 8704);
-    bf16_t* WT_1 = (bf16_t*)(p.ws + WS_W1); bf16_t* WT_2 = (bf16_t*)(p.ws + WS_W2);
-    for (int it = first + slot; it < first + count; it += nslots) { const int blk = it >> 11, r = it & 2047, l = blk >> 1;
-        if ((blk & 1) == 0) transpose_item(p.mlp_w1 + (size_t)l * 1024 * 4096, 1024, 4096, WT_1 + (size_t)l * 4096 * 1024, scr, r, lane);
-        else transpose_item(p.mlp_w2 + (size_t)l * 4096 * 1024, 4096, 1024, WT_2 + (size_t)l * 1024 * 4096, scr, r, lane); }
-}
+    bf16_t* WT_1 = (bf16_t*)(p.ws + WS_W1); bf16_t* WT_2 = (bf16_t*)(p.ws + WS_W2); const float* MOD = (const float*)(p.ws + WS_MOD); float* B1 = (float*)(p.ws + WS_B1);
+    for (int it = first + slot; it < first + count; it += nslots) { const int blk = it >> 11, r = it & 2047, l = blk & 1;
+        if (blk < 2) transpose_item(p.mlp_w2 + (size_t)l * 4096 * 1024, 4096, 1024, WT_2 + (size_t)l * 1024 * 4096, scr, r, lane);
+        else { const float* modl = MOD + (l == 0 ? 0 : 2 * 6144);
+            transpose_item(p.mlp_w1 + (size_t)l * 1024 * 4096, 1024, 4096, WT_1 + (size_t)l * 4096 * 1024, scr, r, lane, p.norm_mlp_g + l * D, modl + 4 * 1024, modl + 3 * 1024, B1 + l * DFF); } }
+}
+
 constexpr int LPD = 34;
 __device__ __forceinline__ void s5_part(CParams& p, LAS unsigned char* lds, int g, int j, int tid) {
     LAS f32x2* LP = (LAS f32x2*)lds;
@@ -515,8 +556,8 @@
     const int G = gridDim.x, bid = blockIdx.x, NGW = G * NWAVES;
 #define PHASE_IDS int tid = threadIdx.x; asm volatile("" : "+v"(tid)); const int lane = tid & 63, wave = __builtin_amdgcn_readfirstlane(tid >> 6), gw = bid * NWAVES + wave; (void)lane; (void)gw; \
     CParams* pp_ = (CParams*)__builtin_amdgcn_kernarg_segment_ptr(); asm volatile("" : "+s"(pp_)); CParams& p = *pp_; unsigned char* ws = p.ws; \
-    bf16_t* WT_in = (bf16_t*)(ws + WS_WIN); bf16_t* WT_out = (bf16_t*)(ws + WS_WOUT); bf16_t* WT_glu = (bf16_t*)(ws + WS_WGLU); bf16_t* WT_1 = (bf16_t*)(ws + WS_W1); bf16_t* WT_2 = (bf16_t*)(ws + WS_W2); bf16_t* WT_pool = (bf16_t*)(ws + WS_WPOOL); float* MOD = (float*)(ws + WS_MOD); float* PR = (float*)(ws + WS_PR); float* PC = (float*)(ws + WS_PC); bf16_t* BUFA = (bf16_t*)(ws + WS_BUFA); float* SLOC = (float*)(ws + WS_SLOC); bf16_t* HD = (bf16_t*)(ws + WS_HD); bf16_t* UG = (bf16_t*)(ws + WS_UG); bf16_t* ZVG = (bf16_t*)(ws + WS_ZVG); bf16_t* YA = (bf16_t*)(ws + WS_YA); bf16_t* MMAT = (bf16_t*)(ws + WS_MMAT); bf16_t* HMAT = (bf16_t*)(ws + WS_HMAT); float* H = p.out; \
-    (void)WT_in; (void)WT_out; (void)WT_glu; (void)WT_1; (void)WT_2; (void)WT_pool; (void)MOD; (void)PR; (void)PC; (void)BUFA; (void)SLOC; (void)HD; (void)UG; (void)ZVG; (void)YA; (void)MMAT; (void)HMAT; (void)H;
+    bf16_t* WT_in = (bf16_t*)(ws + WS_WIN); bf16_t* WT_out = (bf16_t*)(ws + WS_WOUT); bf16_t* WT_glu = (bf16_t*)(ws + WS_WGLU); bf16_t* WT_1 = (bf16_t*)(ws + WS_W1); bf16_t* WT_2 = (bf16_t*)(ws + WS_W2); bf16_t* WT_pool = (bf16_t*)(ws + WS_WPOOL); float* MOD = (float*)(ws + WS_MOD); float* PR = (float*)(ws + WS_PR); float* PC = (float*)(ws + WS_PC); bf16_t* BUFA = (bf16_t*)(ws + WS_BUFA); float* SLOC = (float*)(ws + WS_SLOC); bf16_t* HB = (bf16_t*)(ws + WS_HB); float* SSQ = (float*)(ws + WS_SSP); float* B1V = (float*)(ws + WS_B1); bf16_t* HD = (bf16_t*)(ws + WS_HD); bf16_t* UG = (bf16_t*)(ws + WS_UG); bf16_t* ZVG = (bf16_t*)(ws + WS_ZVG); bf16_t* YA = (bf16_t*)(ws + WS_YA); bf16_t* MMAT = (bf16_t*)(ws + WS_MMAT); bf16_t* HMAT = (bf16_t*)(ws + WS_HMAT); float* H = p.out; \
+    (void)WT_in; (void)WT_out; (void)WT_glu; (void)WT_1; (void)WT_2; (void)WT_pool; (void)MOD; (void)PR; (void)PC; (void)BUFA; (void)SLOC; (void)HB; (void)SSQ; (void)B1V; (void)HD; (void)UG; (void)ZVG; (void)YA; (void)MMAT; (void)HMAT; (void)H;
     unsigned char* ws = p.ws;
     Sched S; S.G = G; S.c = bid;
     unsigned* BAR = (unsigned*)(ws + WS_BAR);
@@ -646,8 +687,8 @@
     for (int rep_ = 0; rep_ < REP(4); ++rep_) { if (rep_) GRID_BAR(); PHASE_IDS
     if (bid >= 64 && G > 64) { for (int i2 = bid - 64; i2 < 160; i2 += G - 64) ada_item(p, lds, i2 < 64 ? 32 + i2 : 32 + i2, tid, wave, lane); }
     else if (G <= 64) { for (int i2 = bid; i2 < 160; i2 += G) ada_item(p, lds, 32 + i2, tid, wave, lane); }
-    if (bid >= 64 && G > 64) mlp_transposes(p, lds, 0, 3072, (bid - 64) * NWAVES + wave, (G - 64) * NWAVES, wave, lane);
-    else if (G <= 64) mlp_transposes(p, lds, 0, 3072, gw, NGW, wave, lane);
+    if (bid >= 64 && G > 64) mlp_transposes(p, lds, 0, 4096, (bid - 64) * NWAVES + wave, (G - 64) * NWAVES, wave, lane);
+    else if (G <= 64) mlp_transposes(p, lds, 0, 4096, gw, NGW, wave, lane);
     for (int it = bid; it < 64; it += G) { const int g = it >> 1, dir = it & 1;
         LAS f32x2* EX = (LAS f32x2*)lds;
         const f32x2 lam = ((const f32x2*)(ws + WS_LAMT))[(g * 2 + dir) * 64 + lane];
@@ -699,8 +740,8 @@
     for (int rep_ = 0; rep_ < REP(5); ++rep_) { if (rep_) GRID_BAR(); PHASE_IDS
     { GemmD g{}; g.A = UG; g.Bt = MMAT; g.lda = UGK; g.ldb = 768; g.K = 768; g.sA = (size_t)UGR * UGK; g.sB = (size_t)512 * 768;
       S.nM = 2; S.nN = 2; S.nB = 32; EpiY E; E.YA = YA; gemm_phase(lds, g, S, E); }
-    if (bid >= 128 && G > 128) mlp_transposes(p, lds, 3072, 3072, (bid - 128) * NWAVES + wave, (G - 128) * NWAVES, wave, lane);
-    else if (G <= 128) { __syncthreads(); mlp_transposes(p, lds, 3072, 3072, gw, NGW, wave, lane); }
+    if (bid >= 128 && G > 128) mlp_transposes(p, lds, 4096, 2048, (bid - 128) * NWAVES + wave, (G - 128) * NWAVES, wave, lane);
+    else if (G <= 128) { __syncthreads(); mlp_transposes(p, lds, 4096, 2048, gw, NGW, wave, lane); }
     }
 #endif
     GRID_BAR();
@@ -718,29 +759,17 @@
 #if PH(7)
     for (int rep_ = 0; rep_ < REP(7); ++rep_) { if (rep_) GRID_BAR(); PHASE_IDS
     { GemmD g{}; g.A = BUFA; g.Bt = WT_out; g.lda = 1024; g.ldb = 1024; g.K = 1024; g.sA = 0; g.sB = 0;
-      S.nM = L / 256; S.nN = 4; S.nB = 1; EpiWout E; E.x = p.x; E.PR = PR; E.PC = PC; E.g1 = MOD + 2 * 1024; E.H = H; gemm_phase(lds, g, S, E); }
+      S.nM = L / 256; S.nN = 4; S.nB = 1; EpiWout E; E.x = p.x; E.PR = PR; E.PC = PC; E.g1 = MOD + 2 * 1024; E.H = H; E.HB = HB; E.SSP = SSQ; gemm_phase(lds, g, S, E); }
     }
 #endif
     GRID_BAR();
 
 #define mod (MOD + (layer == 0 ? 0 : 2 * 6144))
     { constexpr int layer = 0;
-#if PH(10)
-    for (int rep_ = 0; rep_ < REP(10); ++rep_) { if (rep_) GRID_BAR(); PHASE_IDS
-        for (int rowb = gw; rowb < L; rowb += 4 * NGW) { f32x4 v[4][4];
-#pragma unroll
-            for (int r = 0; r < 4; ++r) { const int row = rowb + r * NGW; if (row < L) { const f32x4* hr = (const f32x4*)(H + (size_t)row * D) + lane;
-#pragma unroll
-                for (int j = 0; j < 4; ++j) v[r][j] = hr[64 * j]; } }
-#pragma unroll
-            for (int r = 0; r < 4; ++r) { const int row = rowb + r * NGW; if (row < L) norm_store(v[r], p.norm_mlp_g + layer * D, mod + 3 * 1024, mod + 4 * 1024, BUFA + (size_t)row * D, lane); } }
-    }
-#endif
-        GRID_BAR();
 #if PH(11)
     for (int rep_ = 0; rep_ < REP(11); ++rep_) { if (rep_) GRID_BAR(); PHASE_IDS
-        { GemmD g{}; g.A = BUFA; g.Bt = WT_1 + (size_t)layer * 4096 * 1024; g.lda = 1024; g.ldb = 1024; g.K = 1024; g.sA = 0; g.sB = 0;
-          S.nM = L / 256; S.nN = 16; S.nB = 1; EpiMlp1 E; E.HD = HD; gemm_phase(lds, g, S, E); }
+        { GemmD g{}; g.A = HB; g.Bt = WT_1 + (size_t)layer * 4096 * 1024; g.lda = 1024; g.ldb = 1024; g.K = 1024; g.sA = 0; g.sB = 0;
+          S.nM = L / 256; S.nN = 16; S.nB = 1; EpiMlp1 E; E.HD = HD; E.SS = SSQ + (size_t)layer * L * 16; E.B1 = B1V + layer * DFF; gemm_phase(lds, g, S, E); }
     }
 #endif
         GRID_BAR();
@@ -796,26 +825,14 @@
 #if PH(9)
     for (int rep_ = 0; rep_ < REP(9); ++rep_) { if (rep_) GRID_BAR(); PHASE_IDS
             { GemmD g{}; g.A = BUFA; g.Bt = WT_pool; g.lda = 1024; g.ldb = 256; g.K = 256; g.sA = 256; g.sB = (size_t)256 * 256;
-              S.nM = L / 256; S.nN = 1; S.nB = 4; EpiPool E; E.g1 = mod + 2 * 1024; E.pb = p.pool_b; E.ps = p.pool_scale; E.H = H; gemm_phase(lds, g, S, E); }
+              S.nM = L / 256; S.nN = 1; S.nB = 4; EpiPool E; E.g1 = mod + 2 * 1024; E.pb = p.pool_b; E.ps = p.pool_scale; E.H = H; E.HB = HB; E.SSP = SSQ + (size_t)L * 16; gemm_phase(lds, g, S, E); }
     }
 #endif
             GRID_BAR();
-#if PH(10)
-    for (int rep_ = 0; rep_ < REP(10); ++rep_) { if (rep_) GRID_BAR(); PHASE_IDS
-        for (int rowb = gw; rowb < L; rowb += 4 * NGW) { f32x4 v[4][4];
-#pragma unroll
-            for (int r = 0; r < 4; ++r) { const int row = rowb + r * NGW; if (row < L) { const f32x4* hr = (const f32x4*)(H + (size_t)row * D) + lane;
-#pragma unroll
-                for (int j = 0; j < 4; ++j) v[r][j] = hr[64 * j]; } }
-#pragma unroll
-            for (int r = 0; r < 4; ++r) { const int row = rowb + r * NGW; if (row < L) norm_store(v[r], p.norm_mlp_g + layer * D, mod + 3 * 1024, mod + 4 * 1024, BUFA + (size_t)row * D, lane); } }
-    }
-#endif
-        GRID_BAR();
 #if PH(11)
     for (int rep_ = 0; rep_ < REP(11); ++rep_) { if (rep_) GRID_BAR(); PHASE_IDS
-        { GemmD g{}; g.A = BUFA; g.Bt = WT_1 + (size_t)layer * 4096 * 1024; g.lda = 1024; g.ldb = 1024; g.K = 1024; g.sA = 0; g.sB = 0;
-          S.nM = L / 256; S.nN = 16; S.nB = 1; EpiMlp1 E; E.HD = HD; gemm_phase(lds, g, S, E); }
+        { GemmD g{}; g.A = HB; g.Bt = WT_1 + (size_t)layer * 4096 * 1024; g.lda = 1024; g.ldb = 1024; g.K = 1024; g.sA = 0; g.sB = 0;
+          S.nM = L / 256; S.nN = 16; S.nB = 1; EpiMlp1 E; E.HD = HD; E.SS = SSQ + (size_t)layer * L * 16; E.B1 = B1V + layer * DFF; gemm_phase(lds, g, S, E); }
     }
 #endif
         GRID_BAR();
@@ -860,6 +877,7 @@
     const float** f = (const float**)&p;
     for (int i = 0; i < 29; ++i) f[i] = (const float*)d_in[i];
     p.out = (float*)d_out; p.ws = (unsigned char*)d_ws; p.cg_sync = 0; p.pad = 0;
+    if (hipMemsetAsync((unsigned char*)d_ws + WS_SS, 0, WS_ACC_BYTES, stream) != hipSuccess) { fprintf(stderr, "kernel_launch: hipMemsetAsync of the accumulators failed\n"); return; }
     if (hipMemsetAsync((unsigned char*)d_ws + WS_BAR, 0, (size_t)XCD_BAR_WORDS_C * 4, stream) != hipSuccess) { fprintf(stderr, "kernel_launch: hipMemsetAsync of the barrier words failed\n"); return; }
     void* args[] = {&p};
     hipError_t e = hipLaunchCooperativeKernel((const void*)fwd_megakernel, dim3(grid_blocks), dim3(NTHR), args, LDS_BYTES, stream);
```

New measurement: 1.024 ms. No clear change (-1.8%).
